# Kernel tuning notes

Hardware: AMD Instinct MI355X
Metric: run time of the kernel (lower is better)

The kernel has to match this reference:

```python
"""Hybrid decoder trunk: DEPTH layers, each with a parallel-head-group token-mixing sub-layer
(chunked causal gMLP spatial gating | differential attention | dilated sliding-window mixture |
Conformer convolution module) followed by a squared-ReLU MLP, both wrapped in sandwich RMSNorm.

Inputs:  x (BATCH, SEQ, D_MODEL) float32 plus per-layer parameters stacked on a leading DEPTH axis.
Output:  (BATCH, SEQ, D_MODEL).
"""
import jax, jax.numpy as jnp
from jax import lax
import numpy as np

D_MODEL = 2048
BATCH = 4
SEQ = 2048
DEPTH = 2

MIX_WIDTH = D_MODEL
N_MIXERS = 4
GROUP_WIDTH = MIX_WIDTH // N_MIXERS
GMLP_CHUNK = 128
GMLP_GROUPS = 8
GMLP_GROUP_DIM = GROUP_WIDTH // GMLP_GROUPS
DIFF_HEAD_DIM = 64
DIFF_HEADS = GROUP_WIDTH // (2 * DIFF_HEAD_DIM)
ATTN_BLOCK = 128
DIL_HEAD_DIM = 64
DIL_HEADS = GROUP_WIDTH // DIL_HEAD_DIM
DIL_PATTERNS = ((128, 1), (512, 4), (2048, 16))
CONV_WIDTH = 31
CONV_CH = GROUP_WIDTH
D_FF = 4 * D_MODEL
N_IN_SPLITS = 10
IN_WIDTH = N_IN_SPLITS * GROUP_WIDTH
N_ALIBI_HEADS = DIFF_HEADS + DIL_HEADS
NORM_EPS = 1e-6


def rmsnorm(x, g):
    xf = x.astype(jnp.float32)
    y = xf * lax.rsqrt(jnp.mean(xf * xf, axis=-1, keepdims=True) + NORM_EPS)
    return (y * g.astype(jnp.float32)).astype(x.dtype)


def layernorm_noparam(x):
    xf = x.astype(jnp.float32)
    mu = jnp.mean(xf, axis=-1, keepdims=True)
    xc = xf - mu
    y = xc * lax.rsqrt(jnp.mean(xc * xc, axis=-1, keepdims=True) + NORM_EPS)
    return y.astype(x.dtype)


def alibi_slopes():
    i = jnp.arange(1, N_ALIBI_HEADS + 1, dtype=jnp.float32)
    s = 2.0 ** (-8.0 * i / N_ALIBI_HEADS)
    diff_idx = np.arange(0, N_ALIBI_HEADS, 3)
    dil_idx = np.array([j for j in range(N_ALIBI_HEADS) if j % 3 != 0])
    return s[diff_idx], s[dil_idx]


def gmlp_mixer(u, v, w_s, b_s):
    B, S, _ = u.shape
    u = jax.nn.gelu(u)
    v = layernorm_noparam(jax.nn.gelu(v))
    nc = S // GMLP_CHUNK
    vc = v.reshape(B, nc, GMLP_CHUNK, GMLP_GROUPS, GMLP_GROUP_DIM)
    causal = jnp.tril(jnp.ones((GMLP_CHUNK, GMLP_CHUNK), dtype=bool))
    w = jnp.where(causal[None], w_s, jnp.zeros_like(w_s))
    z = jnp.einsum('gts,bcsgd->bctgd', w, vc) + b_s.T[None, None, :, :, None]
    return u * z.reshape(B, S, GROUP_WIDTH)


def diff_attention(q, k, v, lam, lam_init, subln_g, slopes):
    B, S = q.shape[:2]
    nb = S // ATTN_BLOCK
    scale = DIFF_HEAD_DIM ** -0.5
    key_pos = jnp.arange(S)
    qb = q.reshape(B, nb, ATTN_BLOCK, DIFF_HEADS, 2, DIFF_HEAD_DIM).transpose(1, 0, 2, 3, 4, 5)

    def block(args):
        qi, start = args
        s = jnp.einsum('bqhcd,bkhcd->bhcqk', qi, k).astype(jnp.float32) * scale
        dist = (start + jnp.arange(ATTN_BLOCK))[:, None] - key_pos[None, :]
        bias = -slopes[:, None, None, None] * dist.astype(jnp.float32)
        s = jnp.where(dist >= 0, s + bias, -jnp.inf)
        p = jax.nn.softmax(s, axis=-1)
        a = p[:, :, 0] - lam * p[:, :, 1]
        return jnp.einsum('bhqk,bkhe->bqhe', a.astype(v.dtype), v)

    o = lax.map(block, (qb, jnp.arange(nb) * ATTN_BLOCK))
    o = o.transpose(1, 0, 2, 3, 4).reshape(B, S, DIFF_HEADS, 2 * DIFF_HEAD_DIM)
    o = rmsnorm(o, subln_g) * (1.0 - lam_init)
    return o.reshape(B, S, GROUP_WIDTH)


def dilated_attention(q, k, v, slopes):
    B, S, H, dh = q.shape
    scale = dh ** -0.5
    results = []
    for window, dil in DIL_PATTERNS:
        n = window // dil
        seg = n * dil
        sp = -(-S // seg) * seg
        nb = sp // seg

        def to_classes(t):
            t = jnp.pad(t, ((0, 0), (0, sp - S), (0, 0), (0, 0)))
            t = t.reshape(B, sp // dil, dil, H, dh).transpose(0, 2, 3, 1, 4)
            return t.reshape(B, dil, H, nb, n, dh)

        def with_prev(t):
            prev = jnp.pad(t, ((0, 0), (0, 0), (0, 0), (1, 0), (0, 0), (0, 0)))[:, :, :, :-1]
            return jnp.concatenate([prev, t], axis=4)

        def from_classes(t):
            e = t.shape[-1]
            t = t.reshape(B, dil, H, sp // dil, e).transpose(0, 3, 1, 2, 4).reshape(B, sp, H, e)
            return t[:, :S]

        qc = to_classes(q)
        kb = with_prev(to_classes(k))
        vb = with_prev(to_classes(v))
        s = jnp.einsum('brhcqd,brhckd->brhcqk', qc, kb).astype(jnp.float32) * scale
        step = n + jnp.arange(n)[:, None] - jnp.arange(2 * n)[None, :]
        has_key = (jnp.arange(nb)[:, None, None] > 0) | (jnp.arange(2 * n)[None, None, :] >= n)
        valid = (step >= 0) & (step <= n) & has_key
        bias = -slopes[:, None, None, None] * (step * dil).astype(jnp.float32)
        s = jnp.where(valid, s + bias, -jnp.inf)
        m = jnp.max(s, axis=-1, keepdims=True)
        p = jnp.exp(s - m)
        l = jnp.sum(p, axis=-1, keepdims=True)
        o = jnp.einsum('brhcqk,brhckd->brhcqd', p.astype(v.dtype), vb).astype(jnp.float32)
        results.append((from_classes(m), from_classes(l), from_classes(o)))
    m_all = results[0][0]
    for m_i, _, _ in results[1:]:
        m_all = jnp.maximum(m_all, m_i)
    num = sum(jnp.exp(m_i - m_all) * o_i for m_i, _, o_i in results)
    den = sum(jnp.exp(m_i - m_all) * l_i for m_i, l_i, _ in results)
    return (num / den).astype(q.dtype).reshape(B, S, GROUP_WIDTH)


def conformer_conv(a, gate, w_dw, b_dw, norm_g):
    h = a * jax.nn.sigmoid(gate)
    h = lax.conv_general_dilated(
        h, w_dw[:, None, :].astype(h.dtype), window_strides=(1,), padding=[(CONV_WIDTH - 1, 0)],
        dimension_numbers=('NWC', 'WIO', 'NWC'), feature_group_count=CONV_CH)
    h = rmsnorm(h + b_dw, norm_g)
    return jax.nn.silu(h)


def setup_inputs(seed: int = 0) -> dict:
    key = jax.random.key(seed)
    ks = jax.random.split(key, 20)
    L, f32 = DEPTH, jnp.float32
    nrm = lambda k, shape, scale: jax.random.normal(k, shape, f32) * scale
    gain = lambda k, shape: 1.0 + 0.1 * jax.random.normal(k, shape, f32)
    return {
        "x": jax.random.normal(ks[0], (BATCH, SEQ, D_MODEL), f32),
        "g_mix_pre": gain(ks[1], (L, D_MODEL)),
        "g_mix_post": gain(ks[2], (L, D_MODEL)),
        "w_in": nrm(ks[3], (L, D_MODEL, IN_WIDTH), D_MODEL ** -0.5),
        "gmlp_w": nrm(ks[4], (L, GMLP_GROUPS, GMLP_CHUNK, GMLP_CHUNK), GMLP_CHUNK ** -0.5),
        "gmlp_b": gain(ks[5], (L, GMLP_GROUPS, GMLP_CHUNK)),
        "diff_lam": nrm(ks[6], (L, 4, DIFF_HEAD_DIM), 0.1),
        "diff_subln": gain(ks[7], (L, 2 * DIFF_HEAD_DIM)),
        "conv_w": nrm(ks[8], (L, CONV_WIDTH, CONV_CH), CONV_WIDTH ** -0.5),
        "conv_b": nrm(ks[9], (L, CONV_CH), 0.02),
        "conv_norm": gain(ks[10], (L, CONV_CH)),
        "w_out": nrm(ks[11], (L, MIX_WIDTH, D_MODEL), MIX_WIDTH ** -0.5),
        "g_ffn_pre": gain(ks[12], (L, D_MODEL)),
        "g_ffn_post": gain(ks[13], (L, D_MODEL)),
        "w_ff1": nrm(ks[14], (L, D_MODEL, D_FF), D_MODEL ** -0.5),
        "w_ff2": nrm(ks[15], (L, D_FF, D_MODEL), D_FF ** -0.5),
    }


def reference(x, g_mix_pre, g_mix_post, w_in, gmlp_w, gmlp_b, diff_lam, diff_subln,
              conv_w, conv_b, conv_norm, w_out, g_ffn_pre, g_ffn_post, w_ff1, w_ff2):
    B, S, _ = x.shape
    slopes_diff, slopes_dil = alibi_slopes()
    for li in range(DEPTH):
        h = rmsnorm(x, g_mix_pre[li])
        proj = jnp.einsum('bsd,de->bse', h, w_in[li])
        a_u, a_v, b_q, b_k, b_v, c_q, c_k, c_v, d_a, d_g = jnp.split(proj, N_IN_SPLITS, axis=-1)

        out_a = gmlp_mixer(a_u, a_v, gmlp_w[li], gmlp_b[li])

        lam_init = 0.8 - 0.6 * float(np.exp(-0.3 * li))
        lp = diff_lam[li].astype(jnp.float32)
        lam = jnp.exp(jnp.sum(lp[0] * lp[1])) - jnp.exp(jnp.sum(lp[2] * lp[3])) + lam_init
        out_b = diff_attention(
            b_q.reshape(B, S, DIFF_HEADS, 2, DIFF_HEAD_DIM),
            b_k.reshape(B, S, DIFF_HEADS, 2, DIFF_HEAD_DIM),
            b_v.reshape(B, S, DIFF_HEADS, 2 * DIFF_HEAD_DIM),
            lam, lam_init, diff_subln[li], slopes_diff)

        out_c = dilated_attention(
            c_q.reshape(B, S, DIL_HEADS, DIL_HEAD_DIM),
            c_k.reshape(B, S, DIL_HEADS, DIL_HEAD_DIM),
            c_v.reshape(B, S, DIL_HEADS, DIL_HEAD_DIM),
            slopes_dil)

        out_d = conformer_conv(d_a, d_g, conv_w[li], conv_b[li], conv_norm[li])

        mixed = jnp.concatenate([out_a, out_b, out_c, out_d], axis=-1)
        x = x + rmsnorm(jnp.einsum('bse,ed->bsd', mixed, w_out[li]), g_mix_post[li])

        h = rmsnorm(x, g_ffn_pre[li])
        f = jnp.square(jax.nn.relu(jnp.einsum('bsd,df->bsf', h, w_ff1[li])))
        x = x + rmsnorm(jnp.einsum('bsf,fd->bsd', f, w_ff2[li]), g_ffn_post[li])
    return x
```

## Files before the change

### kernel.hip

```cpp
#include <hip/hip_runtime.h>
#include <hip/hip_cooperative_groups.h>
#include <cstdio>
#include <cstdint>
namespace cg = cooperative_groups;

#ifndef REP_GMLP
#define REP_GMLP 1
#endif
#ifndef REP_DIFF
#define REP_DIFF 1
#endif
#ifndef REP_DIL
#define REP_DIL 1
#endif
#ifndef REP_CONV
#define REP_CONV 1
#endif
#ifndef GEMM_REPS
#define GEMM_REPS 1
#endif
#ifndef MK_N_LAUNCHES
#define MK_N_LAUNCHES 1
#endif

namespace pg8 {
#define PG8_LAS __attribute__((address_space(3)))
typedef unsigned short bf16_t;
typedef short bf16x8 __attribute__((ext_vector_type(8)));
typedef float f32x4 __attribute__((ext_vector_type(4)));
typedef unsigned u32x4 __attribute__((ext_vector_type(4)));
constexpr int BM = 256, BK = 64, HALF = 128, HTB = HALF * BK * 2  , STAGE_BYTES = 8 * HTB, NXCD = 8, WGM = 8;

__host__ __device__ __forceinline__ int lds_byte(int r, int c) { const int st = (r >> 4) * 2 + (c >> 5), rr = r & 15, cc = c & 31, ob = rr * 64 + cc * 2; return st * 1024 + (ob ^ (((ob >> 9) & 1) << 5)); }
__host__ __device__ __forceinline__ void stage_rc(int b, int& R, int& C) { const int st = b / 1024, sb = b % 1024, swz = sb ^ (((sb >> 9) & 1) << 5); R = (st >> 1) * 16 + swz / 64; C = (st & 1) * 32 + (swz % 64) / 2; }
__host__ __device__ __forceinline__ int perm32(int rho) { const int n = rho >> 4, i = rho & 15; return 8 * (i >> 2) + 4 * n + (i & 3); }

struct Unit { int pm, pn; };
struct Gemm { const bf16_t* A; const bf16_t* Bt; int M, N, K; };

struct StaticOrder {
    int nM, nN, nwg, G, c;
    __host__ __device__ void init(int M, int N, int G_, int c_) { nM = M / BM; nN = N / BM; nwg = nM * nN; G = G_; c = c_; }
    __host__ __device__ bool next(int i, Unit& u) const {
        const long L = (long)i * G + c; if (L >= nwg) return false;
        int wgid = (int)L; { const int q = nwg / NXCD, r = nwg % NXCD, xcd = wgid % NXCD, off = wgid / NXCD; wgid = (xcd < r ? xcd * (q + 1) : r * (q + 1) + (xcd - r) * q) + off; }
        const int nig = WGM * nN, gid = wgid / nig, fm = gid * WGM, gsz = (nM - fm) < WGM ? (nM - fm) : WGM;
        u.pm = fm + ((wgid % nig) % gsz); u.pn = (wgid % nig) / gsz; return true;
    }
    __device__ __forceinline__ void a_ready(const Unit&) const {}
    __device__ __forceinline__ void done(const Unit&) const {}
};

__device__ __forceinline__ unsigned cvt_pk_bf16(float lo, float hi) { unsigned r; asm volatile("v_cvt_pk_bf16_f32 %0, %1, %2" : "=v"(r) : "v"(lo), "v"(hi)); return r; }

struct EpiRowScaleBf16 {
    static constexpr bool PERM = true, AFTER_DRAIN = false;
    bf16_t* O; int ldc; const float* rinv; int act;
    __device__ __forceinline__ void operator()(const f32x4 (&acc)[2][2][4][2], const Unit& u, int wr, int wc, int fr, int fq) const {
        const int row0 = u.pm * BM + wr * 64 + fr; const int col0 = u.pn * BM + wc * 32 + 8 * fq;
#pragma unroll
        for (int ai = 0; ai < 2; ++ai)
#pragma unroll
            for (int m = 0; m < 4; ++m) { const int row = row0 + ai * HALF + m * 16; const float s = rinv[row]; bf16_t* rowp = O + (size_t)row * ldc + col0;
#pragma unroll
                for (int bj = 0; bj < 2; ++bj) { f32x4 v0 = acc[ai][bj][m][0] * s, v1 = acc[ai][bj][m][1] * s;
                    if (act) {
#pragma unroll
                        for (int e = 0; e < 4; ++e) { const float a = fmaxf(v0[e], 0.f), b = fmaxf(v1[e], 0.f); v0[e] = a * a; v1[e] = b * b; } }
                    u32x4 w; w.x = cvt_pk_bf16(v0[0], v0[1]); w.y = cvt_pk_bf16(v0[2], v0[3]); w.z = cvt_pk_bf16(v1[0], v1[1]); w.w = cvt_pk_bf16(v1[2], v1[3]);
                    *(u32x4*)(rowp + bj * HALF) = w; } }
    }
};
struct EpiF32Ssq {
    static constexpr bool PERM = false, AFTER_DRAIN = false;
    float* Y; int ldc; float* ssq;
    __device__ __forceinline__ void operator()(const f32x4 (&acc)[2][2][4][2], const Unit& u, int wr, int wc, int fr, int fq) const {
        const int row0 = u.pm * BM + wr * 64 + fr; const int col0 = u.pn * BM + wc * 32 + 4 * fq;
#pragma unroll
        for (int ai = 0; ai < 2; ++ai)
#pragma unroll
            for (int m = 0; m < 4; ++m) { const int row = row0 + ai * HALF + m * 16; float* rowp = Y + (size_t)row * ldc + col0; float s = 0.f;
#pragma unroll
                for (int bj = 0; bj < 2; ++bj)
#pragma unroll
                    for (int n = 0; n < 2; ++n) { const f32x4 v = acc[ai][bj][m][n]; s += (v[0] * v[0] + v[1] * v[1]) + (v[2] * v[2] + v[3] * v[3]); *(f32x4*)(rowp + bj * HALF + n * 16) = v; }
                s += __shfl_xor(s, 16); s += __shfl_xor(s, 32);
                if (fq == 0) ssq[(size_t)row * 32 + u.pn * 4 + wc] = s; }
    }
};

template <class Epi, class Sched, bool ALIGN_EPI = false, bool SP2 = false>
__device__ __forceinline__ void gemm_phase(PG8_LAS unsigned char* lds, const Gemm g, const Sched& S, const Epi& E, const int tid) {
    const int wid = __builtin_amdgcn_readfirstlane(tid >> 6), lane = tid & 63, wr = wid >> 2, wc = wid & 3, fr = lane & 15, fq = lane >> 4;
    const int K = g.K, nt = K / BK;
    unsigned voffA[2], voffB[2];
#pragma unroll
    for (int i = 0; i < 2; ++i) { int R, C; stage_rc(tid * 16 + i * 8192, R, C); const int Rb = Epi::PERM ? ((R & ~31) + perm32(R & 31)) : R;
        voffA[i] = (unsigned)(R * K + C) * 2u; voffB[i] = (unsigned)(Rb * K + C) * 2u; }
    const size_t kstep = (size_t)(BK * 2);
    const size_t hstep = (size_t)HALF * K * 2;
    const size_t tstep = 2 * hstep;
    const unsigned ldsw = (unsigned)wid * 1024u;
    const int aoff = lds_byte(wr * 64 + fr, fq * 8), boff = lds_byte(wc * 32 + fr, fq * 8);
#define PG8_SA(b, h) (((b) * 2 + (h)) * HTB)
#define PG8_SB(b, h) ((4 + (b) * 2 + (h)) * HTB)
#define PG8_STAGE(bufoff, gbase, voff) do { _Pragma("unroll") for (int _i = 0; _i < 2; ++_i) \
        __builtin_amdgcn_global_load_lds((const unsigned*)((const char*)(gbase) + (voff)[_i]), (PG8_LAS unsigned*)(lds + (bufoff) + ldsw + _i * 8192), 16, 0, 0); } while (0)
#define PG8_LDA(dst, b, h) do { _Pragma("unroll") for (int m = 0; m < 4; ++m) _Pragma("unroll") for (int k = 0; k < 2; ++k) dst[m][k] = *(const PG8_LAS bf16x8*)(lds + PG8_SA(b, h) + aoff + m * 2048 + k * 1024); } while (0)
#define PG8_LDB(dst, b, h) do { _Pragma("unroll") for (int n = 0; n < 2; ++n) _Pragma("unroll") for (int k = 0; k < 2; ++k) dst[n][k] = *(const PG8_LAS bf16x8*)(lds + PG8_SB(b, h) + boff + n * 2048 + k * 1024); } while (0)
#define PG8_MMA(ai, bj, At, Bt) do { __builtin_amdgcn_s_setprio(1); _Pragma("unroll") for (int m = 0; m < 4; ++m) _Pragma("unroll") for (int n = 0; n < 2; ++n) _Pragma("unroll") for (int k = 0; k < 2; ++k) \
        acc[ai][bj][m][n] = __builtin_amdgcn_mfma_f32_16x16x32_bf16(Bt[n][k], At[m][k], acc[ai][bj][m][n], 0, 0, 0); __builtin_amdgcn_s_setprio(0); } while (0)
#define PG8_WAIT_V(n) asm volatile("s_waitcnt vmcnt(" #n ")" ::: "memory")
#define PG8_WAIT_L(n) asm volatile("s_waitcnt lgkmcnt(" #n ")" ::: "memory")
#define PG8_BAR __builtin_amdgcn_s_barrier()
#define PG8_SCHED __builtin_amdgcn_sched_barrier(0)
    Unit cur, nxt; int ui = 0;
    if (!S.next(0, cur)) return;
    f32x4 acc[2][2][4][2];
#pragma unroll
    for (int a = 0; a < 2; ++a)
#pragma unroll
        for (int b = 0; b < 2; ++b)
#pragma unroll
            for (int m = 0; m < 4; ++m)
#pragma unroll
                for (int n = 0; n < 2; ++n) acc[a][b][m][n] = (f32x4){0.f, 0.f, 0.f, 0.f};
    bf16x8 At[4][2], B0[2][2], B1[2][2];
    const char* cA = (const char*)g.A + (size_t)cur.pm * tstep; const char* cB = (const char*)g.Bt + (size_t)cur.pn * tstep;
    S.a_ready(cur);
    if constexpr (SP2) {
        PG8_STAGE(PG8_SB(0, 0), cB, voffB); PG8_STAGE(PG8_SB(0, 1), cB + hstep, voffB); PG8_STAGE(PG8_SA(0, 0), cA, voffA); PG8_STAGE(PG8_SA(0, 1), cA + hstep, voffA);
        if (wr == 1) PG8_BAR;
        PG8_WAIT_V(2); PG8_BAR;
        PG8_STAGE(PG8_SB(1, 0), cB + kstep, voffB); PG8_STAGE(PG8_SA(1, 0), cA + kstep, voffA); PG8_STAGE(PG8_SB(1, 1), cB + hstep + kstep, voffB);
        PG8_WAIT_V(6); PG8_BAR;
    } else {
        PG8_STAGE(PG8_SB(0, 0), cB, voffB); PG8_STAGE(PG8_SA(0, 0), cA, voffA); PG8_STAGE(PG8_SB(0, 1), cB + hstep, voffB); PG8_STAGE(PG8_SA(0, 1), cA + hstep, voffA);
        if (wr == 1) PG8_BAR;
        PG8_WAIT_V(4); PG8_BAR;
        PG8_STAGE(PG8_SB(1, 0), cB + kstep, voffB); PG8_STAGE(PG8_SA(1, 0), cA + kstep, voffA); PG8_STAGE(PG8_SB(1, 1), cB + hstep + kstep, voffB);
        PG8_WAIT_V(6); PG8_BAR;
    }
    for (;;) {
        const bool has_next = S.next(ui + 1, nxt);
        const char* nA = has_next ? (const char*)g.A + (size_t)nxt.pm * tstep : cA; const char* nB = has_next ? (const char*)g.Bt + (size_t)nxt.pn * tstep : cB;
        for (int t = 0; t < nt; t += 2) {
            const bool last = (t == nt - 2);
            const char* a1 = cA + (size_t)(t + 1) * kstep;
            const char* a2 = last ? nA : cA + (size_t)(t + 2) * kstep; const char* b2 = last ? nB : cB + (size_t)(t + 2) * kstep;
            const char* a3 = a2 + kstep; const char* b3 = b2 + kstep;
            if (last && has_next) S.a_ready(nxt);
            if constexpr (SP2) {
            PG8_LDB(B0, 0, 0); PG8_LDB(B1, 0, 1); PG8_SCHED; PG8_LDA(At, 0, 0); PG8_STAGE(PG8_SA(1, 1), a1 + hstep, voffA);
            PG8_WAIT_V(8); PG8_WAIT_L(0); PG8_BAR; PG8_MMA(0, 0, At, B0); PG8_MMA(0, 1, At, B1); PG8_BAR; PG8_SCHED;
            PG8_LDA(At, 0, 1); PG8_STAGE(PG8_SB(0, 0), b2, voffB); PG8_STAGE(PG8_SB(0, 1), b2 + hstep, voffB); PG8_STAGE(PG8_SA(0, 0), a2, voffA);
            PG8_WAIT_V(8); PG8_WAIT_L(0); PG8_BAR; PG8_MMA(1, 0, At, B0); PG8_MMA(1, 1, At, B1); PG8_BAR; PG8_SCHED;
            PG8_LDB(B0, 1, 0); PG8_LDB(B1, 1, 1); PG8_SCHED; PG8_LDA(At, 1, 0); PG8_STAGE(PG8_SA(0, 1), a2 + hstep, voffA);
            PG8_WAIT_V(8); PG8_WAIT_L(0); PG8_BAR; PG8_MMA(0, 0, At, B0); PG8_MMA(0, 1, At, B1); PG8_BAR; PG8_SCHED;
            PG8_LDA(At, 1, 1); PG8_STAGE(PG8_SB(1, 0), b3, voffB); PG8_STAGE(PG8_SB(1, 1), b3 + hstep, voffB); PG8_STAGE(PG8_SA(1, 0), a3, voffA);
            PG8_WAIT_V(8); PG8_WAIT_L(0); PG8_BAR; PG8_MMA(1, 0, At, B0); PG8_MMA(1, 1, At, B1); PG8_BAR; PG8_SCHED;
            } else {
            PG8_LDB(B0, 0, 0); PG8_SCHED; PG8_LDA(At, 0, 0); PG8_STAGE(PG8_SA(1, 1), a1 + hstep, voffA);
            PG8_WAIT_L(8); PG8_BAR; PG8_WAIT_L(0); PG8_MMA(0, 0, At, B0); PG8_BAR; PG8_SCHED;
            PG8_LDB(B1, 0, 1); PG8_STAGE(PG8_SB(0, 0), b2, voffB);
            PG8_BAR; PG8_WAIT_L(0); PG8_MMA(0, 1, At, B1); PG8_BAR;
            PG8_LDA(At, 0, 1); PG8_STAGE(PG8_SA(0, 0), a2, voffA);
            PG8_BAR; PG8_WAIT_L(0); PG8_MMA(1, 0, At, B0); PG8_BAR; PG8_SCHED;
            PG8_STAGE(PG8_SB(0, 1), b2 + hstep, voffB);
            PG8_WAIT_V(6); PG8_BAR; PG8_MMA(1, 1, At, B1); PG8_BAR;
            PG8_LDB(B0, 1, 0); PG8_SCHED; PG8_LDA(At, 1, 0); PG8_STAGE(PG8_SA(0, 1), a2 + hstep, voffA);
            PG8_WAIT_L(8); PG8_BAR; PG8_WAIT_L(0); PG8_MMA(0, 0, At, B0); PG8_BAR; PG8_SCHED;
            PG8_LDB(B1, 1, 1); PG8_STAGE(PG8_SB(1, 0), b3, voffB);
            PG8_BAR; PG8_WAIT_L(0); PG8_MMA(0, 1, At, B1); PG8_BAR;
            PG8_LDA(At, 1, 1); PG8_STAGE(PG8_SA(1, 0), a3, voffA);
            PG8_BAR; PG8_WAIT_L(0); PG8_MMA(1, 0, At, B0); PG8_BAR; PG8_SCHED;
            PG8_STAGE(PG8_SB(1, 1), b3 + hstep, voffB);
            PG8_WAIT_V(6); PG8_BAR; PG8_MMA(1, 1, At, B1); PG8_BAR;
            }
        }
        if constexpr (ALIGN_EPI) { if (wr == 0) PG8_BAR; }
        if constexpr (!Epi::AFTER_DRAIN) { E(acc, cur, wr, wc, fr, fq); S.done(cur); }
        if (!has_next) break;
#pragma unroll
        for (int a = 0; a < 2; ++a)
#pragma unroll
            for (int b = 0; b < 2; ++b)
#pragma unroll
                for (int m = 0; m < 4; ++m)
#pragma unroll
                    for (int n = 0; n < 2; ++n) acc[a][b][m][n] = (f32x4){0.f, 0.f, 0.f, 0.f};
        cur = nxt; cA = nA; cB = nB; ++ui;
        if constexpr (ALIGN_EPI) { if (wr == 1) PG8_BAR; }
    }
    PG8_WAIT_V(0);
    if constexpr (!ALIGN_EPI) { if (wr == 0) PG8_BAR; }
    PG8_BAR;
#undef PG8_SA
#undef PG8_SB
#undef PG8_STAGE
#undef PG8_LDA
#undef PG8_LDB
#undef PG8_MMA
#undef PG8_WAIT_V
#undef PG8_WAIT_L
#undef PG8_BAR
#undef PG8_SCHED
}
}

constexpr int NWAVES = 8;
constexpr int N_LAUNCHES = MK_N_LAUNCHES;
constexpr int DEPTH = 2, NB = 4, SEQ = 2048, DM = 2048, M = NB * SEQ, INW = 5120, DFF = 8192;
constexpr int NPHASE = 1 + 7 * DEPTH;
constexpr float NORM_EPS = 1e-6f;
constexpr float LOG2E = 1.4426950408889634f;
constexpr int C_AU = 0, C_AV = 512, C_BQ = 1024, C_BK = 1536, C_BV = 2048, C_CQ = 2560, C_CK = 3072, C_CV = 3584, C_DA = 4096, C_DG = 4608;

constexpr size_t MiB = 1u << 20;
constexpr size_t WS_RINV = 1 * MiB, WS_SSQ = 2 * MiB;
constexpr size_t WS_W = 4 * MiB, W_LAYER = 92 * MiB, W_IN = 0, W_OUT = 20 * MiB, W_FF1 = 28 * MiB, W_FF2 = 60 * MiB;
constexpr size_t WS_XB = 188 * MiB;
constexpr size_t WS_R = 220 * MiB, R_PROJ = 0, R_MIXED = 80 * MiB, R_Y1 = 112 * MiB, R_F = 0, R_Y2 = 128 * MiB;
constexpr size_t WS_END = 412 * MiB;

constexpr int RING_BYTES = 131072;
constexpr int LDS_BYTES = 147456;

#define LAS __attribute__((address_space(3)))
typedef unsigned short bf16;
typedef unsigned v4u __attribute__((ext_vector_type(4)));
typedef float f32x4 __attribute__((ext_vector_type(4)));
#define LDS_WAIT() asm volatile("s_waitcnt lgkmcnt(0)" ::: "memory")

__device__ __forceinline__ unsigned f2bf(float f) { unsigned u = __builtin_bit_cast(unsigned, f); return (u + 0x7fffu + ((u >> 16) & 1u)) >> 16; }
__device__ __forceinline__ unsigned pk2(float lo, float hi) { return f2bf(lo) | (f2bf(hi) << 16); }
__device__ __forceinline__ float bf_lo(unsigned u) { return __uint_as_float(u << 16); }
__device__ __forceinline__ float bf_hi(unsigned u) { return __uint_as_float(u & 0xffff0000u); }
__device__ __forceinline__ float bf1(bf16 h) { return __uint_as_float(((unsigned)h) << 16); }
__device__ __forceinline__ float wave_sum(float v) {
#pragma unroll
    for (int o = 1; o < 64; o <<= 1) v += __shfl_xor(v, o);
    return v;
}
__device__ __forceinline__ float gelu_tanh(float x) { const float z = 0.7978845608028654f * (x + 0.044715f * x * x * x); return x / (1.f + __expf(-2.f * z)); }
__device__ __forceinline__ float sigmoidf_(float x) { return 1.f / (1.f + __expf(-x)); }

struct Args { const float* in[16]; float* out; unsigned char* ws; int ph_lo, ph_hi; };

struct Ctx {
    int tid, lane, wave, G, blk;
    LAS unsigned char* lds;
};

__device__ __forceinline__ void p0_transpose_item(const float* W, int K, int N, bf16* WT, const float* gk, LAS float* scr, int item, int lane) {
    const int nblk = N / 32, kb = item / nblk, nb = item % nblk, k0 = 64 * kb, n0 = 32 * nb;
#pragma unroll 8
    for (int i = 0; i < 32; ++i) { const int kk = 2 * i + (lane >> 5); const float sc = gk ? gk[k0 + kk] : 1.f; scr[kk * 33 + (lane & 31)] = W[(size_t)(k0 + kk) * N + n0 + (lane & 31)] * sc; }
    LDS_WAIT(); asm volatile("" ::: "memory");
    const int c = lane & 7;
#pragma unroll
    for (int j = 0; j < 4; ++j) { const int n = (lane >> 3) + 8 * j; const LAS float* s = scr + (8 * c) * 33 + n;
        v4u o; o.x = pk2(s[0 * 33], s[1 * 33]); o.y = pk2(s[2 * 33], s[3 * 33]); o.z = pk2(s[4 * 33], s[5 * 33]); o.w = pk2(s[6 * 33], s[7 * 33]);
        *(v4u*)(WT + (size_t)(n0 + n) * K + k0 + 8 * c) = o; }
    LDS_WAIT(); asm volatile("" ::: "memory");
}

__device__ __forceinline__ void p0_prologue(const Ctx& C, const Args& a) {
    LAS float* scr = (LAS float*)(C.lds + C.wave * 16384);
    const int gw = C.blk * NWAVES + C.wave, NGW = C.G * NWAVES;
    constexpr int I_IN = (DM / 64) * (INW / 32), I_OUT = (DM / 64) * (DM / 32), I_F1 = (DM / 64) * (DFF / 32), I_F2 = (DFF / 64) * (DM / 32);
    constexpr int PER_LAYER = I_IN + I_OUT + I_F1 + I_F2;
    for (int it = gw; it < DEPTH * PER_LAYER; it += NGW) {
        const int li = it / PER_LAYER; int r = it % PER_LAYER;
        unsigned char* wb = a.ws + WS_W + (size_t)li * W_LAYER;
        if (r < I_IN) { p0_transpose_item(a.in[3] + (size_t)li * DM * INW, DM, INW, (bf16*)(wb + W_IN), a.in[1] + li * DM, scr, r, C.lane); continue; } r -= I_IN;
        if (r < I_OUT) { p0_transpose_item(a.in[11] + (size_t)li * DM * DM, DM, DM, (bf16*)(wb + W_OUT), nullptr, scr, r, C.lane); continue; } r -= I_OUT;
        if (r < I_F1) { p0_transpose_item(a.in[14] + (size_t)li * DM * DFF, DM, DFF, (bf16*)(wb + W_FF1), a.in[12] + li * DM, scr, r, C.lane); continue; } r -= I_F1;
        p0_transpose_item(a.in[15] + (size_t)li * DFF * DM, DFF, DM, (bf16*)(wb + W_FF2), nullptr, scr, r, C.lane);
    }
    if (C.blk == 0 && C.tid < 64 * DEPTH) ((unsigned*)a.ws)[C.tid] = 0u;
    const float* x = a.in[0]; bf16* xb = (bf16*)(a.ws + WS_XB); float* rinv = (float*)(a.ws + WS_RINV);
    for (int m = gw; m < M; m += NGW) {
        const f32x4* xr = (const f32x4*)(x + (size_t)m * DM) + C.lane; unsigned long long* o8 = (unsigned long long*)(xb + (size_t)m * DM) + C.lane; float s = 0.f;
#pragma unroll
        for (int j = 0; j < 8; ++j) { const f32x4 v = xr[64 * j]; s += (v.x * v.x + v.y * v.y) + (v.z * v.z + v.w * v.w);
            o8[64 * j] = (unsigned long long)pk2(v.x, v.y) | ((unsigned long long)pk2(v.z, v.w) << 32); }
        s = wave_sum(s);
        if (C.lane == 0) rinv[m] = 1.f / sqrtf(s * (1.f / DM) + NORM_EPS);
    }
}

__device__ __forceinline__ void resid_phase(const Ctx& C, const Args& a, const float* xold, const float* y, const float* g) {
    const int gw = C.blk * NWAVES + C.wave, NGW = C.G * NWAVES;
    const float* ssq = (const float*)(a.ws + WS_SSQ); bf16* xb = (bf16*)(a.ws + WS_XB); float* rinv = (float*)(a.ws + WS_RINV);
    for (int m = gw; m < M; m += NGW) {
        float p = (C.lane < 32) ? ssq[(size_t)m * 32 + C.lane] : 0.f; p = wave_sum(p);
        const float rs = 1.f / sqrtf(p * (1.f / DM) + NORM_EPS);
        const f32x4* xr = (const f32x4*)(xold + (size_t)m * DM) + C.lane; const f32x4* yr = (const f32x4*)(y + (size_t)m * DM) + C.lane; const f32x4* gr = (const f32x4*)g + C.lane;
        f32x4* orow = (f32x4*)(a.out + (size_t)m * DM) + C.lane; unsigned long long* o8 = (unsigned long long*)(xb + (size_t)m * DM) + C.lane; float s = 0.f;
#pragma unroll
        for (int j = 0; j < 8; ++j) { const f32x4 xv = xr[64 * j], yv = yr[64 * j], gv = gr[64 * j]; const f32x4 v = xv + yv * rs * gv;
            s += (v.x * v.x + v.y * v.y) + (v.z * v.z + v.w * v.w); orow[64 * j] = v;
            o8[64 * j] = (unsigned long long)pk2(v.x, v.y) | ((unsigned long long)pk2(v.z, v.w) << 32); }
        s = wave_sum(s);
        if (C.lane == 0) rinv[m] = 1.f / sqrtf(s * (1.f / DM) + NORM_EPS);
    }
}

__device__ __forceinline__ void att_key(const bf16* kp, const bf16* vp, float bias2, const float (&q)[64], float& m, float& l, float (&o)[64]) {
    float s = 0.f;
#pragma unroll
    for (int c = 0; c < 8; ++c) { const uint4 kk = ((const uint4*)kp)[c];
        s += q[8 * c + 0] * bf_lo(kk.x) + q[8 * c + 1] * bf_hi(kk.x) + q[8 * c + 2] * bf_lo(kk.y) + q[8 * c + 3] * bf_hi(kk.y)
           + q[8 * c + 4] * bf_lo(kk.z) + q[8 * c + 5] * bf_hi(kk.z) + q[8 * c + 6] * bf_lo(kk.w) + q[8 * c + 7] * bf_hi(kk.w); }
    s += bias2;
    if (s > m) { const float al = __builtin_amdgcn_exp2f(m - s); l *= al;
#pragma unroll
        for (int d = 0; d < 64; ++d) o[d] *= al;
        m = s; }
    const float p = __builtin_amdgcn_exp2f(s - m);
    l += p;
#pragma unroll
    for (int c = 0; c < 8; ++c) { const uint4 vv = ((const uint4*)vp)[c];
        o[8 * c + 0] += p * bf_lo(vv.x); o[8 * c + 1] += p * bf_hi(vv.x); o[8 * c + 2] += p * bf_lo(vv.y); o[8 * c + 3] += p * bf_hi(vv.y);
        o[8 * c + 4] += p * bf_lo(vv.z); o[8 * c + 5] += p * bf_hi(vv.z); o[8 * c + 6] += p * bf_lo(vv.w); o[8 * c + 7] += p * bf_hi(vv.w); }
}
__device__ __forceinline__ void load_q64(const bf16* qp, float sc, float (&q)[64]) {
#pragma unroll
    for (int c = 0; c < 8; ++c) { const uint4 qq = ((const uint4*)qp)[c];
        q[8 * c + 0] = sc * bf_lo(qq.x); q[8 * c + 1] = sc * bf_hi(qq.x); q[8 * c + 2] = sc * bf_lo(qq.y); q[8 * c + 3] = sc * bf_hi(qq.y);
        q[8 * c + 4] = sc * bf_lo(qq.z); q[8 * c + 5] = sc * bf_hi(qq.z); q[8 * c + 6] = sc * bf_lo(qq.w); q[8 * c + 7] = sc * bf_hi(qq.w); }
}
__device__ __forceinline__ void store64_bf16(bf16* op, const float (&o)[64]) {
#pragma unroll
    for (int c = 0; c < 8; ++c) { v4u w; w.x = pk2(o[8 * c + 0], o[8 * c + 1]); w.y = pk2(o[8 * c + 2], o[8 * c + 3]); w.z = pk2(o[8 * c + 4], o[8 * c + 5]); w.w = pk2(o[8 * c + 6], o[8 * c + 7]);
        ((v4u*)op)[c] = w; }
}

typedef float f32x16 __attribute__((ext_vector_type(16)));
typedef short v4i16_t __attribute__((ext_vector_type(4)));
typedef short bf16x8_t __attribute__((ext_vector_type(8)));
constexpr int D_KRS = 272, D_VRS = 320, D_KB = 64 * D_KRS, D_VB = 64 * D_VRS;
constexpr int D_K0 = 0, D_K1 = D_KB, D_V0 = 2 * D_KB, D_V1 = 2 * D_KB + D_VB;
__device__ __forceinline__ unsigned cvtpk(float lo, float hi) { unsigned r; asm volatile("v_cvt_pk_bf16_f32 %0, %1, %2" : "=v"(r) : "v"(lo), "v"(hi)); return r; }
__device__ __forceinline__ v4i16_t tr_read(LAS unsigned char* p) { return __builtin_amdgcn_ds_read_tr16_b64_v4i16((LAS v4i16_t*)p); }

__device__ __forceinline__ void diff_unit(const Ctx& C, const Args& a, int li, int bh, int qblk, float lam, float lam_init) {
    const bf16* proj = (const bf16*)(a.ws + WS_R + R_PROJ); bf16* mixed = (bf16*)(a.ws + WS_R + R_MIXED);
    const int b = bh >> 2, h = bh & 3;
    const int lane = C.lane, r32 = lane & 31, hi = lane >> 5, map = C.wave >> 2, sl = C.wave & 3;
    const int qw0 = qblk * 128 + 32 * sl, qpos = qw0 + r32;
    const bf16* kvbase = proj + (size_t)b * SEQ * INW;
    LAS unsigned char* lds = C.lds;
    bf16x8_t qf[4];
    { const bf16* qp = kvbase + (size_t)qpos * INW + C_BQ + h * 128 + map * 64 + 8 * hi;
#pragma unroll
      for (int d0 = 0; d0 < 4; ++d0) qf[d0] = *(const bf16x8_t*)(qp + 16 * d0); }
    const float slope2 = exp2f(-8.f * (float)(3 * h + 1) / 12.f) * LOG2E; const float C2 = 0.125f * LOG2E;
    f32x16 O[4];
#pragma unroll
    for (int i = 0; i < 4; ++i)
#pragma unroll
        for (int r = 0; r < 16; ++r) O[i][r] = 0.f;
    float m = -INFINITY, l = 0.f;
    const int NT = 2 * qblk + 2;
    v4u kreg[2], vreg[2];
#define D_GLOAD(t) do { _Pragma("unroll") for (int i_ = 0; i_ < 2; ++i_) { const int id_ = C.tid + 512 * i_, row_ = id_ >> 4, ch_ = id_ & 15; \
        const bf16* rp_ = kvbase + (size_t)((t) * 64 + row_) * INW + h * 128 + ch_ * 8; kreg[i_] = *(const v4u*)(rp_ + C_BK); vreg[i_] = *(const v4u*)(rp_ + C_BV); } } while (0)
#define D_LSTORE(buf) do { _Pragma("unroll") for (int i_ = 0; i_ < 2; ++i_) { const int id_ = C.tid + 512 * i_, row_ = id_ >> 4, ch_ = id_ & 15; \
        *(LAS v4u*)(lds + ((buf) ? D_K1 : D_K0) + row_ * D_KRS + ch_ * 16) = kreg[i_]; *(LAS v4u*)(lds + ((buf) ? D_V1 : D_V0) + row_ * D_VRS + ch_ * 16) = vreg[i_]; } } while (0)
    D_GLOAD(0); D_LSTORE(0);
    __syncthreads();
    const int koff = r32 * D_KRS + map * 128 + hi * 16;
    const int voff = (4 * hi + ((lane & 15) >> 2)) * D_VRS + (16 * ((lane >> 4) & 1) + 4 * (lane & 3)) * 2;
    for (int t = 0; t < NT; ++t) {
        const int buf = t & 1;
        if (t + 1 < NT) D_GLOAD(t + 1);
        const int k0 = t * 64;
        if (k0 <= qw0 + 31) {
            LAS unsigned char* kb_ = lds + (buf ? D_K1 : D_K0) + koff; LAS unsigned char* vb_ = lds + (buf ? D_V1 : D_V0) + voff;
            f32x16 p0, p1;
#pragma unroll
            for (int r = 0; r < 16; ++r) { p0[r] = 0.f; p1[r] = 0.f; }
#pragma unroll
            for (int d0 = 0; d0 < 4; ++d0) { const bf16x8_t kf0 = *(LAS bf16x8_t*)(kb_ + d0 * 32), kf1 = *(LAS bf16x8_t*)(kb_ + 32 * D_KRS + d0 * 32);
                p0 = __builtin_amdgcn_mfma_f32_32x32x16_bf16(kf0, qf[d0], p0, 0, 0, 0); p1 = __builtin_amdgcn_mfma_f32_32x32x16_bf16(kf1, qf[d0], p1, 0, 0, 0); }
            const float bb = slope2 * (float)(k0 + 4 * hi - qpos);
#pragma unroll
            for (int r = 0; r < 16; ++r) { const int c = (r & 3) + 8 * (r >> 2); p0[r] = fmaf(p0[r], C2, bb + slope2 * (float)c); p1[r] = fmaf(p1[r], C2, bb + slope2 * (float)(c + 32)); }
            if (k0 + 63 > qw0) {
#pragma unroll
                for (int r = 0; r < 16; ++r) { const int kp = k0 + 4 * hi + (r & 3) + 8 * (r >> 2); if (kp > qpos) p0[r] = -INFINITY; if (kp + 32 > qpos) p1[r] = -INFINITY; }
            }
            float tmax = fmaxf(p0[0], p1[0]);
#pragma unroll
            for (int r = 1; r < 16; ++r) tmax = fmaxf(tmax, fmaxf(p0[r], p1[r]));
            tmax = fmaxf(tmax, __shfl_xor(tmax, 32));
            const float mn = fmaxf(m, tmax), al = __builtin_amdgcn_exp2f(m - mn); m = mn;
            float rs = 0.f;
#pragma unroll
            for (int r = 0; r < 16; ++r) { p0[r] = __builtin_amdgcn_exp2f(p0[r] - mn); p1[r] = __builtin_amdgcn_exp2f(p1[r] - mn); rs += p0[r] + p1[r]; }
            l = l * al + rs;
#pragma unroll
            for (int i = 0; i < 4; ++i)
#pragma unroll
                for (int r = 0; r < 16; ++r) O[i][r] *= al;
            bf16x8_t pb[4];
            { v4u w;
              w.x = cvtpk(p0[0], p0[1]); w.y = cvtpk(p0[2], p0[3]); w.z = cvtpk(p0[4], p0[5]); w.w = cvtpk(p0[6], p0[7]); pb[0] = __builtin_bit_cast(bf16x8_t, w);
              w.x = cvtpk(p0[8], p0[9]); w.y = cvtpk(p0[10], p0[11]); w.z = cvtpk(p0[12], p0[13]); w.w = cvtpk(p0[14], p0[15]); pb[1] = __builtin_bit_cast(bf16x8_t, w);
              w.x = cvtpk(p1[0], p1[1]); w.y = cvtpk(p1[2], p1[3]); w.z = cvtpk(p1[4], p1[5]); w.w = cvtpk(p1[6], p1[7]); pb[2] = __builtin_bit_cast(bf16x8_t, w);
              w.x = cvtpk(p1[8], p1[9]); w.y = cvtpk(p1[10], p1[11]); w.z = cvtpk(p1[12], p1[13]); w.w = cvtpk(p1[14], p1[15]); pb[3] = __builtin_bit_cast(bf16x8_t, w); }
#pragma unroll
            for (int ks = 0; ks < 4; ++ks)
#pragma unroll
                for (int i = 0; i < 4; ++i) { LAS unsigned char* vp = vb_ + (16 * ks) * D_VRS + i * 64;
                    const v4i16_t t0 = tr_read(vp), t1 = tr_read(vp + 8 * D_VRS);
                    const bf16x8_t vf = (bf16x8_t){t0[0], t0[1], t0[2], t0[3], t1[0], t1[1], t1[2], t1[3]};
                    O[i] = __builtin_amdgcn_mfma_f32_32x32x16_bf16(vf, pb[ks], O[i], 0, 0, 0); }
        }
        if (t + 1 < NT) D_LSTORE(buf ^ 1);
        __syncthreads();
    }
#undef D_GLOAD
#undef D_LSTORE
    l += __shfl_xor(l, 32);
    { const float inv = 1.f / l;
#pragma unroll
      for (int i = 0; i < 4; ++i)
#pragma unroll
          for (int r = 0; r < 16; ++r) O[i][r] *= inv; }
    LAS float* X = (LAS float*)lds;
    if (map == 1) {
#pragma unroll
        for (int i = 0; i < 4; ++i)
#pragma unroll
            for (int r = 0; r < 16; ++r) X[(sl * 64 + i * 16 + r) * 64 + lane] = O[i][r];
    }
    __syncthreads();
    if (map == 0) {
        float ss = 0.f;
#pragma unroll
        for (int i = 0; i < 4; ++i)
#pragma unroll
            for (int r = 0; r < 16; ++r) { const float o = O[i][r] - lam * X[(sl * 64 + i * 16 + r) * 64 + lane]; O[i][r] = o; ss += o * o; }
        ss += __shfl_xor(ss, 32);
        const float rr = (1.f - lam_init) / sqrtf(ss * (1.f / 128.f) + NORM_EPS);
        const float* sg = a.in[7] + li * 128;
        bf16* orow = mixed + ((size_t)b * SEQ + qpos) * DM + 512 + h * 128;
#pragma unroll
        for (int i = 0; i < 4; ++i)
#pragma unroll
            for (int g = 0; g < 4; ++g) { const int d = i * 32 + 8 * g + 4 * hi; const f32x4 gv = *(const f32x4*)(sg + d);
                uint2 wv; wv.x = pk2(O[i][4 * g] * rr * gv.x, O[i][4 * g + 1] * rr * gv.y); wv.y = pk2(O[i][4 * g + 2] * rr * gv.z, O[i][4 * g + 3] * rr * gv.w);
                *(uint2*)(orow + d) = wv; }
    }
    __syncthreads();
}

constexpr int DL_VRS = 192, DL_VST = 32 * DL_VRS;
constexpr size_t DP_O = 0, DP_M = 32 * MiB, DP_L = 33 * MiB;
__device__ __forceinline__ void dil_tile(const Ctx& C, const bf16* kvb, int dil, int rc, int J0, float slope2, LAS unsigned char* vst, float& m, float& l, f32x16 (&O)[2]) {
    const int lane = C.lane, r32 = lane & 31, hi = lane >> 5;
    const int J = J0 + r32; const size_t t = (size_t)dil * J + rc;
    bf16x8_t qf[4];
#pragma unroll
    for (int d0 = 0; d0 < 4; ++d0) qf[d0] = *(const bf16x8_t*)(kvb + t * INW + C_CQ + 16 * d0 + 8 * hi);
    m = -INFINITY; l = 0.f;
#pragma unroll
    for (int i = 0; i < 2; ++i)
#pragma unroll
        for (int r = 0; r < 16; ++r) O[i][r] = 0.f;
    const int c_hi = J0 >> 5; const int c_lo = (c_hi - 4 < 0) ? 0 : c_hi - 4;
    const float sd2 = slope2 * (float)dil, C2 = 0.125f * LOG2E;
    const int voff = (4 * hi + ((lane & 15) >> 2)) * DL_VRS + (16 * ((lane >> 4) & 1) + 4 * (lane & 3)) * 2;
    bf16x8_t kf[4]; v4u vr[4];
#define DL_LOADKV(c) do { const bf16* kp_ = kvb + ((size_t)dil * (32 * (c) + r32) + rc) * INW + C_CK + 8 * hi; \
        _Pragma("unroll") for (int d0 = 0; d0 < 4; ++d0) kf[d0] = *(const bf16x8_t*)(kp_ + 16 * d0); \
        _Pragma("unroll") for (int i_ = 0; i_ < 4; ++i_) { const int p_ = lane + 64 * i_; vr[i_] = *(const v4u*)(kvb + ((size_t)dil * (32 * (c) + (p_ >> 3)) + rc) * INW + C_CV + (p_ & 7) * 8); } } while (0)
    DL_LOADKV(c_lo);
    for (int c = c_lo; c <= c_hi; ++c) {
        bf16x8_t kc[4]; v4u vc[4];
#pragma unroll
        for (int i = 0; i < 4; ++i) { kc[i] = kf[i]; vc[i] = vr[i]; }
        if (c < c_hi) DL_LOADKV(c + 1);
#pragma unroll
        for (int i = 0; i < 4; ++i) { const int p_ = lane + 64 * i; *(LAS v4u*)(vst + (p_ >> 3) * DL_VRS + (p_ & 7) * 16) = vc[i]; }
        f32x16 p;
#pragma unroll
        for (int r = 0; r < 16; ++r) p[r] = 0.f;
#pragma unroll
        for (int d0 = 0; d0 < 4; ++d0) p = __builtin_amdgcn_mfma_f32_32x32x16_bf16(kc[d0], qf[d0], p, 0, 0, 0);
        const int jb = 32 * c + 4 * hi;
        const float bb = sd2 * (float)(jb - J);
#pragma unroll
        for (int r = 0; r < 16; ++r) p[r] = fmaf(p[r], C2, bb + sd2 * (float)((r & 3) + 8 * (r >> 2)));
        if (c == c_hi) {
#pragma unroll
            for (int r = 0; r < 16; ++r) if (jb + (r & 3) + 8 * (r >> 2) > J) p[r] = -INFINITY;
        }
        if (c == c_hi - 4) {
#pragma unroll
            for (int r = 0; r < 16; ++r) if (jb + (r & 3) + 8 * (r >> 2) < J - 128) p[r] = -INFINITY;
        }
        float tmax = p[0];
#pragma unroll
        for (int r = 1; r < 16; ++r) tmax = fmaxf(tmax, p[r]);
        tmax = fmaxf(tmax, __shfl_xor(tmax, 32));
        const float mn = fmaxf(m, tmax), al = __builtin_amdgcn_exp2f(m - mn); m = mn;
        float rs = 0.f;
#pragma unroll
        for (int r = 0; r < 16; ++r) { p[r] = __builtin_amdgcn_exp2f(p[r] - mn); rs += p[r]; }
        l = l * al + rs;
#pragma unroll
        for (int i = 0; i < 2; ++i)
#pragma unroll
            for (int r = 0; r < 16; ++r) O[i][r] *= al;
        bf16x8_t pb[2];
        { v4u w;
          w.x = cvtpk(p[0], p[1]); w.y = cvtpk(p[2], p[3]); w.z = cvtpk(p[4], p[5]); w.w = cvtpk(p[6], p[7]); pb[0] = __builtin_bit_cast(bf16x8_t, w);
          w.x = cvtpk(p[8], p[9]); w.y = cvtpk(p[10], p[11]); w.z = cvtpk(p[12], p[13]); w.w = cvtpk(p[14], p[15]); pb[1] = __builtin_bit_cast(bf16x8_t, w); }
        asm volatile("s_waitcnt lgkmcnt(0)" ::: "memory");
#pragma unroll
        for (int ks = 0; ks < 2; ++ks)
#pragma unroll
            for (int i = 0; i < 2; ++i) { LAS unsigned char* vp = vst + voff + (16 * ks) * DL_VRS + i * 64;
                const v4i16_t t0 = tr_read(vp), t1 = tr_read(vp + 8 * DL_VRS);
                const bf16x8_t vf = (bf16x8_t){t0[0], t0[1], t0[2], t0[3], t1[0], t1[1], t1[2], t1[3]};
                O[i] = __builtin_amdgcn_mfma_f32_32x32x16_bf16(vf, pb[ks], O[i], 0, 0, 0); }
        asm volatile("s_waitcnt lgkmcnt(0)" ::: "memory");
    }
#undef DL_LOADKV
    l += __shfl_xor(l, 32);
}
__device__ __forceinline__ void dil_unit(const Ctx& C, const Args& a, int b, int h, int seg) {
    const bf16* proj = (const bf16*)(a.ws + WS_R + R_PROJ); bf16* mixed = (bf16*)(a.ws + WS_R + R_MIXED);
    unsigned char* part = a.ws + WS_R + R_Y1;
    float* PO = (float*)(part + DP_O); float* PM = (float*)(part + DP_M); float* PL = (float*)(part + DP_L);
    const bf16* kvb = proj + (size_t)b * SEQ * INW + h * 64;
    const int lane = C.lane, r32 = lane & 31, hi = lane >> 5;
    const int sidx = 3 * (h >> 1) + 1 + (h & 1);
    const float slope2 = exp2f(-8.f * (float)(sidx + 1) / 12.f) * LOG2E;
    LAS unsigned char* vst = C.lds + C.wave * DL_VST;
    const size_t qbase = (size_t)(b * 8 + h) * SEQ;
    float m, l; f32x16 O[2];
#pragma unroll 1
    for (int i = 0; i < 4; ++i) { const int tl = C.wave * 4 + i, pat = tl >> 4, k = tl & 15;
        const int dil = pat ? 4 : 1, rc = pat ? (k >> 2) : 0, J0 = pat ? (128 * seg + 32 * (k & 3)) : (512 * seg + 32 * k);
        dil_tile(C, kvb, dil, rc, J0, slope2, vst, m, l, O);
        const size_t idx = (size_t)pat * 65536 + qbase + (size_t)dil * (J0 + r32) + rc;
#pragma unroll
        for (int ii = 0; ii < 2; ++ii)
#pragma unroll
            for (int g = 0; g < 4; ++g) *(f32x4*)(PO + idx * 64 + ii * 32 + 8 * g + 4 * hi) = (f32x4){O[ii][4 * g], O[ii][4 * g + 1], O[ii][4 * g + 2], O[ii][4 * g + 3]};
        if (hi == 0) { PM[idx] = m; PL[idx] = l; } }
    __syncthreads();
#pragma unroll 1
    for (int i = 0; i < 2; ++i) { const int rc = C.wave * 2 + i, J0 = 32 * seg;
        dil_tile(C, kvb, 16, rc, J0, slope2, vst, m, l, O);
        const size_t t = (size_t)16 * (J0 + r32) + rc, i1 = qbase + t, i2 = 65536 + qbase + t;
        const float m1 = PM[i1], l1 = PL[i1], m2 = PM[i2], l2 = PL[i2];
        const float mx = fmaxf(m, fmaxf(m1, m2));
        const float w3 = __builtin_amdgcn_exp2f(m - mx), w1 = __builtin_amdgcn_exp2f(m1 - mx), w2 = __builtin_amdgcn_exp2f(m2 - mx);
        const float inv = 1.f / (w3 * l + w1 * l1 + w2 * l2);
        bf16* orow = mixed + ((size_t)b * SEQ + t) * DM + 1024 + h * 64;
#pragma unroll
        for (int ii = 0; ii < 2; ++ii)
#pragma unroll
            for (int g = 0; g < 4; ++g) { const int d = ii * 32 + 8 * g + 4 * hi; const f32x4 o1 = *(const f32x4*)(PO + i1 * 64 + d), o2 = *(const f32x4*)(PO + i2 * 64 + d);
                const float v0 = (w3 * O[ii][4 * g] + w1 * o1.x + w2 * o2.x) * inv, v1 = (w3 * O[ii][4 * g + 1] + w1 * o1.y + w2 * o2.y) * inv;
                const float v2 = (w3 * O[ii][4 * g + 2] + w1 * o1.z + w2 * o2.z) * inv, v3 = (w3 * O[ii][4 * g + 3] + w1 * o1.w + w2 * o2.w) * inv;
                uint2 wv; wv.x = pk2(v0, v1); wv.y = pk2(v2, v3); *(uint2*)(orow + d) = wv; } }
    __syncthreads();
}

constexpr int G_VRS = 1088;
__device__ __forceinline__ void gmlp_unit(const Ctx& C, const Args& a, int li, int unit) {
    const bf16* proj = (const bf16*)(a.ws + WS_R + R_PROJ); bf16* mixed = (bf16*)(a.ws + WS_R + R_MIXED);
    const size_t row0 = (size_t)unit * 128;
    LAS unsigned char* vn = C.lds;
    const int lane = C.lane, r32 = lane & 31, hi = lane >> 5;
#pragma unroll 4
    for (int tt = 0; tt < 16; ++tt) { const int t = C.wave * 16 + tt;
        const v4u vv = *(const v4u*)(proj + (row0 + t) * INW + C_AV + lane * 8);
        float v[8] = {bf_lo(vv.x), bf_hi(vv.x), bf_lo(vv.y), bf_hi(vv.y), bf_lo(vv.z), bf_hi(vv.z), bf_lo(vv.w), bf_hi(vv.w)}; float s = 0.f;
#pragma unroll
        for (int e = 0; e < 8; ++e) { v[e] = gelu_tanh(v[e]); s += v[e]; }
        const float mean = wave_sum(s) * (1.f / 512.f); float s2 = 0.f;
#pragma unroll
        for (int e = 0; e < 8; ++e) { v[e] -= mean; s2 += v[e] * v[e]; }
        const float rstd = 1.f / sqrtf(wave_sum(s2) * (1.f / 512.f) + NORM_EPS);
        v4u w; w.x = pk2(v[0] * rstd, v[1] * rstd); w.y = pk2(v[2] * rstd, v[3] * rstd); w.z = pk2(v[4] * rstd, v[5] * rstd); w.w = pk2(v[6] * rstd, v[7] * rstd);
        *(LAS v4u*)(vn + t * G_VRS + lane * 16) = w; }
    __syncthreads();
    const int g = C.wave;
    const float* W = a.in[4] + ((size_t)li * 8 + g) * 128 * 128; const float* bs = a.in[5] + ((size_t)li * 8 + g) * 128;
    const int aoff = (8 * hi + ((lane & 15) >> 2)) * G_VRS + (g * 64 + 16 * ((lane >> 4) & 1) + 4 * (lane & 3)) * 2;
#pragma unroll 1
    for (int tb = 0; tb < 4; ++tb) {
        f32x16 acc[2];
#pragma unroll
        for (int i = 0; i < 2; ++i)
#pragma unroll
            for (int r = 0; r < 16; ++r) acc[i][r] = 0.f;
        const int t = tb * 32 + r32;
        const float* wrow = W + t * 128 + 8 * hi;
#pragma unroll 2
        for (int ks = 0; ks <= 2 * tb + 1; ++ks) { const int s0 = 16 * ks, sb = s0 + 8 * hi;
            const f32x4 w0 = *(const f32x4*)(wrow + s0), w1 = *(const f32x4*)(wrow + s0 + 4);
            float wv[8] = {w0.x, w0.y, w0.z, w0.w, w1.x, w1.y, w1.z, w1.w};
#pragma unroll
            for (int j = 0; j < 8; ++j) if (sb + j > t) wv[j] = 0.f;
            v4u wp; wp.x = cvtpk(wv[0], wv[1]); wp.y = cvtpk(wv[2], wv[3]); wp.z = cvtpk(wv[4], wv[5]); wp.w = cvtpk(wv[6], wv[7]);
            const bf16x8_t bfrag = __builtin_bit_cast(bf16x8_t, wp);
#pragma unroll
            for (int i = 0; i < 2; ++i) { LAS unsigned char* vp = vn + aoff + s0 * G_VRS + i * 64;
                const v4i16_t t0 = tr_read(vp), t1 = tr_read(vp + 4 * G_VRS);
                const bf16x8_t af = (bf16x8_t){t0[0], t0[1], t0[2], t0[3], t1[0], t1[1], t1[2], t1[3]};
                acc[i] = __builtin_amdgcn_mfma_f32_32x32x16_bf16(af, bfrag, acc[i], 0, 0, 0); } }
        const float bt = bs[t];
        const bf16* urow = proj + (row0 + t) * INW + C_AU + g * 64; bf16* orow = mixed + (row0 + t) * DM + g * 64;
#pragma unroll
        for (int i = 0; i < 2; ++i)
#pragma unroll
            for (int gq = 0; gq < 4; ++gq) { const int d = i * 32 + 8 * gq + 4 * hi; const uint2 uu = *(const uint2*)(urow + d);
                const float u0 = gelu_tanh(bf_lo(uu.x)), u1 = gelu_tanh(bf_hi(uu.x)), u2 = gelu_tanh(bf_lo(uu.y)), u3 = gelu_tanh(bf_hi(uu.y));
                uint2 wv2; wv2.x = pk2(u0 * (acc[i][4 * gq] + bt), u1 * (acc[i][4 * gq + 1] + bt)); wv2.y = pk2(u2 * (acc[i][4 * gq + 2] + bt), u3 * (acc[i][4 * gq + 3] + bt));
                *(uint2*)(orow + d) = wv2; }
    }
    __syncthreads();
}

__device__ __forceinline__ void conv_unit(const Ctx& C, const Args& a, int li, int unit) {
    const bf16* proj = (const bf16*)(a.ws + WS_R + R_PROJ); bf16* mixed = (bf16*)(a.ws + WS_R + R_MIXED);
    const int b = unit >> 6, t0 = (unit & 63) * 32, c = C.tid;
    LAS float* hs = (LAS float*)C.lds;
    const float* cw = a.in[8] + (size_t)li * 31 * 512;
#pragma unroll
    for (int k = 0; k < 8; ++k) { const int i = C.wave + 8 * k; const int s = t0 - 30 + i;
        if (i < 62) { float hv[8];
#pragma unroll
            for (int e = 0; e < 8; ++e) hv[e] = 0.f;
            if (s >= 0) { const bf16* pr = proj + ((size_t)b * SEQ + s) * INW + C.lane * 8; const v4u av = *(const v4u*)(pr + C_DA), gv = *(const v4u*)(pr + C_DG);
                hv[0] = bf_lo(av.x) * sigmoidf_(bf_lo(gv.x)); hv[1] = bf_hi(av.x) * sigmoidf_(bf_hi(gv.x)); hv[2] = bf_lo(av.y) * sigmoidf_(bf_lo(gv.y)); hv[3] = bf_hi(av.y) * sigmoidf_(bf_hi(gv.y));
                hv[4] = bf_lo(av.z) * sigmoidf_(bf_lo(gv.z)); hv[5] = bf_hi(av.z) * sigmoidf_(bf_hi(gv.z)); hv[6] = bf_lo(av.w) * sigmoidf_(bf_lo(gv.w)); hv[7] = bf_hi(av.w) * sigmoidf_(bf_hi(gv.w)); }
            *(LAS f32x4*)(hs + i * 512 + C.lane * 8) = (f32x4){hv[0], hv[1], hv[2], hv[3]}; *(LAS f32x4*)(hs + i * 512 + C.lane * 8 + 4) = (f32x4){hv[4], hv[5], hv[6], hv[7]}; } }
    float w[31];
#pragma unroll
    for (int k = 0; k < 31; ++k) w[k] = cw[k * 512 + c];
    const float bd = a.in[9][li * 512 + c];
    __syncthreads();
#pragma unroll 1
    for (int j = 0; j < 32; ++j) { float acc = bd;
#pragma unroll
        for (int k = 0; k < 31; ++k) acc += w[k] * hs[(j + k) * 512 + c];
        hs[j * 512 + c] = acc; }
    __syncthreads();
    const float* ng = a.in[10] + li * 512 + C.lane * 8;
#pragma unroll 1
    for (int jj = 0; jj < 4; ++jj) { const int j = C.wave * 4 + jj; float v[8]; float ss = 0.f;
#pragma unroll
        for (int e = 0; e < 8; ++e) { v[e] = hs[j * 512 + C.lane * 8 + e]; ss += v[e] * v[e]; }
        const float r = 1.f / sqrtf(wave_sum(ss) * (1.f / 512.f) + NORM_EPS);
#pragma unroll
        for (int e = 0; e < 8; ++e) { const float hn = v[e] * r * ng[e]; v[e] = hn * sigmoidf_(hn); }
        v4u wv; wv.x = pk2(v[0], v[1]); wv.y = pk2(v[2], v[3]); wv.z = pk2(v[4], v[5]); wv.w = pk2(v[6], v[7]);
        *(v4u*)(mixed + ((size_t)b * SEQ + t0 + j) * DM + 1536 + C.lane * 8) = wv; }
    __syncthreads();
}

#define LAUNDER(Cn, Cs) Ctx Cn = Cs; { int t_ = Cs.tid; asm volatile("" : "+v"(t_)); Cn.tid = t_; Cn.lane = t_ & 63; }
__device__ __forceinline__ int next_item(const Ctx& C, unsigned* ctr) {
    volatile LAS unsigned* word = (volatile LAS unsigned*)(C.lds + LDS_BYTES - 16);
    __syncthreads();
    if (C.tid == 0) *word = atomicAdd(ctr, 1u);
    __syncthreads();
    return (int)*word;
}
__device__ __forceinline__ void mixer_phase(const Ctx& C0, const Args& a, int li, int qsel = 0) {
    const float* lp = a.in[6] + li * 256;
    const float d01 = wave_sum(lp[C0.lane] * lp[64 + C0.lane]), d23 = wave_sum(lp[128 + C0.lane] * lp[192 + C0.lane]);
    const float lam_init = 0.8f - 0.6f * expf(-0.3f * (float)li);
    const float lam = expf(d01) - expf(d23) + lam_init;
    unsigned* ctr = (unsigned*)a.ws + 64 * li + 32 * qsel;
    for (;;) {
        int it = next_item(C0, ctr);
        if (it >= 64 + 256 + 128 + 256) break;
        Ctx C = C0; { int t_ = C0.tid; asm volatile("" : "+v"(t_)); C.tid = t_; C.lane = t_ & 63; }
        if (it < 64) { for (int rp_ = 0; rp_ < REP_GMLP; ++rp_) { LAUNDER(Cr, C); gmlp_unit(Cr, a, li, it); } continue; } it -= 64;
        if (it < 256) { for (int rp_ = 0; rp_ < REP_DIFF; ++rp_) { LAUNDER(Cr, C); diff_unit(Cr, a, li, it & 15, 15 - (it >> 4), lam, lam_init); } continue; } it -= 256;
        if (it < 128) { for (int rp_ = 0; rp_ < REP_DIL; ++rp_) { LAUNDER(Cr, C); dil_unit(Cr, a, it >> 5, (it >> 2) & 7, it & 3); } continue; } it -= 128;
        for (int rp_ = 0; rp_ < REP_CONV; ++rp_) { LAUNDER(Cr, C); conv_unit(Cr, a, li, it); }
    }
}

#define XB_TMO      128
#define XB_XCNT(j)  (256  + 64 * (j))
#define XB_XSUB(j)  (1280 + 64 * (j))
#define XB_XGEN(j)  (2304 + 64 * (j))
#define XB_TOP      3328
#define XB_TOPGEN   3392
#define XCD_BAR_WORDS 3456
#define XB_SPIN_CAP (1u << 18)
__device__ __forceinline__ unsigned xb_ld(unsigned* p)              { return __hip_atomic_load(p, __ATOMIC_RELAXED, __HIP_MEMORY_SCOPE_AGENT); }
__device__ __forceinline__ unsigned xb_add(unsigned* p, unsigned v) { return __hip_atomic_fetch_add(p, v, __ATOMIC_RELAXED, __HIP_MEMORY_SCOPE_AGENT); }
__device__ __forceinline__ unsigned xb_xcc_id() { return (unsigned)__builtin_amdgcn_s_getreg((3 << 11) | 20) & 0xFu; }
#define XB_SPIN(cond, bar) do { unsigned _sp = 0; while (cond) { __builtin_amdgcn_s_sleep(1); \
    if ((++_sp & 255u) == 0u) { if (xb_ld(&(bar)[XB_TMO])) break; if (_sp > XB_SPIN_CAP) { atomicAdd(&(bar)[XB_TMO], 1u); break; } } } } while (0)
struct XcdBarrier { unsigned* bar; unsigned x; volatile LAS unsigned* st; };
__device__ __forceinline__ XcdBarrier xcd_barrier_post(unsigned* bar, volatile LAS unsigned* st) {
    XcdBarrier b; b.bar = bar; b.x = xb_xcc_id(); b.st = st;
    if (threadIdx.x == 0) (void)xb_add(&bar[XB_XCNT(b.x)], 1u);
    return b;
}
__device__ __forceinline__ void xcd_barrier_complete(unsigned* bar, unsigned x, unsigned& nloc, unsigned& nx) {
    const unsigned G = gridDim.x * gridDim.y * gridDim.z;
    unsigned sum, cnt, mine, sp = 0u;
    for (;;) {
        sum = 0u; cnt = 0u; mine = 0u;
#pragma unroll
        for (unsigned j = 0; j < 16; ++j) { const unsigned c = xb_ld(&bar[XB_XCNT(j)]); sum += c; cnt += (c > 0u) ? 1u : 0u; mine = (j == x) ? c : mine; }
        if (sum == G) break;
        __builtin_amdgcn_s_sleep(1);
        if ((++sp & 255u) == 0u) { if (xb_ld(&bar[XB_TMO])) break; if (sp > XB_SPIN_CAP) { atomicAdd(&bar[XB_TMO], 1u); break; } }
    }
    nloc = mine > 0u ? mine : 1u; nx = cnt > 0u ? cnt : 1u;
}
__device__ __forceinline__ void xcd_barrier(const XcdBarrier& b) {
    asm volatile("s_waitcnt vmcnt(0)" ::: "memory");
    __syncthreads();
    if (threadIdx.x == 0) {
        unsigned* bar = b.bar;
        __builtin_amdgcn_s_waitcnt(0);
        unsigned nloc = b.st[0], nx = b.st[1];
        if (nloc == 0u) { xcd_barrier_complete(bar, b.x, nloc, nx); b.st[0] = nloc; b.st[1] = nx; }
        const unsigned old = xb_add(&bar[XB_XSUB(b.x)], 1u);
        const unsigned gen = old / nloc;
        if (old + 1u == (gen + 1u) * nloc) {
            __builtin_amdgcn_fence(__ATOMIC_RELEASE, "agent");
            asm volatile("s_waitcnt vmcnt(0)" ::: "memory");
            const unsigned og = xb_add(&bar[XB_TOP], 1u);
            const unsigned tg = og / nx;
            if (og + 1u == (tg + 1u) * nx) xb_add(&bar[XB_TOPGEN], 1u);
            else XB_SPIN(xb_ld(&bar[XB_TOPGEN]) == tg, bar);
            __builtin_amdgcn_fence(__ATOMIC_ACQUIRE, "agent");
            xb_add(&bar[XB_XGEN(b.x)], 1u);
            asm volatile("s_waitcnt vmcnt(0)" ::: "memory");
        } else {
            XB_SPIN(xb_ld(&bar[XB_XGEN(b.x)]) == gen, bar);
            __builtin_amdgcn_fence(__ATOMIC_ACQUIRE, "agent");
            asm volatile("s_waitcnt vmcnt(0)" ::: "memory");
        }
    }
    __syncthreads();
}
constexpr size_t WS_BAR = 65536;
constexpr size_t CTL_ZERO_BYTES = 131072;

__global__ void __launch_bounds__(NWAVES * 64, 2) mk_fwd(Args args) {
    extern __shared__ __attribute__((aligned(16))) unsigned char lds[];
    Ctx C; C.tid = threadIdx.x; C.lane = C.tid & 63; C.wave = __builtin_amdgcn_readfirstlane(C.tid >> 6); C.G = gridDim.x; C.blk = blockIdx.x; C.lds = (LAS unsigned char*)lds;
    const int lo = args.ph_lo, hi = args.ph_hi;
    unsigned char* ws = args.ws;
    float* rinv = (float*)(ws + WS_RINV); float* ssq = (float*)(ws + WS_SSQ);
    bf16* xb = (bf16*)(ws + WS_XB); bf16* proj = (bf16*)(ws + WS_R + R_PROJ); bf16* mixed = (bf16*)(ws + WS_R + R_MIXED);
    float* y1 = (float*)(ws + WS_R + R_Y1); float* y2 = (float*)(ws + WS_R + R_Y2); bf16* fb = (bf16*)(ws + WS_R + R_F);
#define IN(k) (lo <= (k) && (k) < hi)
    { volatile LAS unsigned* st_ = (volatile LAS unsigned*)((LAS unsigned char*)lds + LDS_BYTES - 32); if (threadIdx.x < 2) st_[threadIdx.x] = 0u; }
    __syncthreads();
    const XcdBarrier xbar = xcd_barrier_post((unsigned*)(ws + WS_BAR), (volatile LAS unsigned*)((LAS unsigned char*)lds + LDS_BYTES - 32));
#define SEAM(k) do { if (IN(k) && IN((k) + 1)) { if ((k) == 0) cg::this_grid().sync(); else xcd_barrier(xbar); } } while (0)
    if (IN(0)) { p0_prologue(C, args); }
    SEAM(0);
    for (int li = 0; li < DEPTH; ++li) {
        const int p = 1 + 7 * li;
        unsigned char* wb = ws + WS_W + (size_t)li * W_LAYER;
        asm volatile("" : "+s"(wb), "+s"(xb), "+s"(proj), "+s"(mixed), "+s"(y1), "+s"(y2), "+s"(fb), "+s"(rinv), "+s"(ssq));
        Ctx Cl; { int t_ = threadIdx.x, b_ = blockIdx.x, g_ = gridDim.x; asm volatile("" : "+v"(t_), "+s"(b_), "+s"(g_));
            Cl.tid = t_; Cl.lane = t_ & 63; Cl.wave = __builtin_amdgcn_readfirstlane(t_ >> 6); Cl.G = g_; Cl.blk = b_; Cl.lds = (LAS unsigned char*)lds; }
        if (IN(p + 0)) {
            pg8::Gemm g{xb, (const bf16*)(wb + W_IN), M, INW, DM}; pg8::StaticOrder S; S.init(M, INW, Cl.G, Cl.blk);
            pg8::EpiRowScaleBf16 E{proj, INW, rinv, 0};
            for (int rep_ = 0; rep_ < GEMM_REPS; ++rep_) { int t2_ = Cl.tid; asm volatile("" : "+v"(t2_)); pg8::gemm_phase<pg8::EpiRowScaleBf16, pg8::StaticOrder, true, true>(Cl.lds, g, S, E, t2_); }
        }
        SEAM(p + 0);
        if (IN(p + 1)) { mixer_phase(Cl, args, li);
#ifdef PROBE_MIX2
            cg::this_grid().sync(); mixer_phase(Cl, args, li, 1);
#endif
        }
        SEAM(p + 1);
        if (IN(p + 2)) {
            pg8::Gemm g{mixed, (const bf16*)(wb + W_OUT), M, DM, DM}; pg8::StaticOrder S; S.init(M, DM, Cl.G, Cl.blk);
            pg8::EpiF32Ssq E{y1, DM, ssq};
            for (int rep_ = 0; rep_ < GEMM_REPS; ++rep_) { int t2_ = Cl.tid; asm volatile("" : "+v"(t2_)); pg8::gemm_phase<pg8::EpiF32Ssq, pg8::StaticOrder, true, true>(Cl.lds, g, S, E, t2_); }
        }
        SEAM(p + 2);
        if (IN(p + 3)) { resid_phase(Cl, args, li == 0 ? args.in[0] : args.out, y1, args.in[2] + li * DM); }
        SEAM(p + 3);
        if (IN(p + 4)) {
            pg8::Gemm g{xb, (const bf16*)(wb + W_FF1), M, DFF, DM}; pg8::StaticOrder S; S.init(M, DFF, Cl.G, Cl.blk);
            pg8::EpiRowScaleBf16 E{fb, DFF, rinv, 1};
            for (int rep_ = 0; rep_ < GEMM_REPS; ++rep_) { int t2_ = Cl.tid; asm volatile("" : "+v"(t2_)); pg8::gemm_phase<pg8::EpiRowScaleBf16, pg8::StaticOrder, true, true>(Cl.lds, g, S, E, t2_); }
        }
        SEAM(p + 4);
        if (IN(p + 5)) {
            pg8::Gemm g{fb, (const bf16*)(wb + W_FF2), M, DM, DFF}; pg8::StaticOrder S; S.init(M, DM, Cl.G, Cl.blk);
            pg8::EpiF32Ssq E{y2, DM, ssq};
            for (int rep_ = 0; rep_ < GEMM_REPS; ++rep_) { int t2_ = Cl.tid; asm volatile("" : "+v"(t2_)); pg8::gemm_phase<pg8::EpiF32Ssq, pg8::StaticOrder, true, true>(Cl.lds, g, S, E, t2_); }
        }
        SEAM(p + 5);
        if (IN(p + 6)) { resid_phase(Cl, args, args.out, y2, args.in[13] + li * DM); }
        SEAM(p + 6);
    }
#undef IN
#undef SEAM
}

extern "C" void kernel_launch(void* const* d_in, const int* in_sizes, int n_in, void* d_out, int out_size, void* d_ws, size_t ws_size, hipStream_t stream) {
    static int grid = 0;
    if (grid == 0) {
        if (n_in != 16 || in_sizes[0] != M * DM || out_size != M * DM || ws_size < WS_END) { fprintf(stderr, "kernel_launch: unexpected shapes (n_in %d, in0 %d, out %d, ws %zu); nothing launched\n", n_in, n_in > 0 ? in_sizes[0] : -1, out_size, ws_size); grid = -1; return; }
        int dev = 0, cus = 0, per_cu = 0;
        if (hipGetDevice(&dev) != hipSuccess || hipDeviceGetAttribute(&cus, hipDeviceAttributeMultiprocessorCount, dev) != hipSuccess) { grid = -1; return; }
        if (hipFuncSetAttribute((const void*)mk_fwd, hipFuncAttributeMaxDynamicSharedMemorySize, LDS_BYTES) != hipSuccess) { fprintf(stderr, "kernel_launch: hipFuncSetAttribute failed\n"); grid = -1; return; }
        if (hipOccupancyMaxActiveBlocksPerMultiprocessor(&per_cu, (const void*)mk_fwd, NWAVES * 64, LDS_BYTES) != hipSuccess || per_cu < 1) { fprintf(stderr, "kernel_launch: occupancy query says %d\n", per_cu); per_cu = 1; }
        (void)hipGetLastError();
        grid = cus;
    }
    if (grid < 0) return;
    if (hipMemsetAsync(d_ws, 0, CTL_ZERO_BYTES, stream) != hipSuccess) { fprintf(stderr, "kernel_launch: hipMemsetAsync failed\n"); return; }
    Args a{};
    for (int i = 0; i < 16; ++i) a.in[i] = (const float*)d_in[i];
    a.out = (float*)d_out; a.ws = (unsigned char*)d_ws;
    if (N_LAUNCHES == 1) {
        a.ph_lo = 0; a.ph_hi = NPHASE;
        void* kargs[] = {&a};
        hipError_t e = hipLaunchCooperativeKernel((const void*)mk_fwd, dim3(grid), dim3(NWAVES * 64), kargs, LDS_BYTES, stream);
        if (e != hipSuccess) fprintf(stderr, "kernel_launch: cooperative launch failed: %s (grid %d)\n", hipGetErrorString(e), grid);
    } else {
        for (int k = 0; k < NPHASE; ++k) {
            a.ph_lo = k; a.ph_hi = k + 1;
            hipLaunchKernelGGL(mk_fwd, dim3(grid), dim3(NWAVES * 64), LDS_BYTES, stream, a);
        }
    }
}
```

Before: 2.055 ms.

## Store GEMM outputs and residual stream in bf16, retune mixers and transposes

The out-projection and FF2 GEMM epilogues now write bf16 instead of fp32. The residual phase reads the bf16 residual stream and writes fp32 output only on the last layer, which cuts global memory traffic in the residual and epilogue phases. Several unrelated changes ride along: a 64x64 weight-transpose tile with vectorised loads, software-pipelined V transpose reads in differential attention, finer dilated-attention work units with dilated items scheduled first, unrolled gMLP weight prefetch, and a grid-sync choice in the seam macro. Keeping the residual in bf16 across layers adds rounding error compared with the fp32 reference.

```diff
diff --git a/kernel.hip b/kernel.hip
--- a/kernel.hip
+++ b/kernel.hip
@@ -71,19 +71,20 @@
                     *(u32x4*)(rowp + bj * HALF) = w; } }
     }
 };
-struct EpiF32Ssq {
-    static constexpr bool PERM = false, AFTER_DRAIN = false;
-    float* Y; int ldc; float* ssq;
+struct EpiBf16Ssq {
+    static constexpr bool PERM = true, AFTER_DRAIN = false;
+    bf16_t* Y; int ldc; float* ssq;
     __device__ __forceinline__ void operator()(const f32x4 (&acc)[2][2][4][2], const Unit& u, int wr, int wc, int fr, int fq) const {
-        const int row0 = u.pm * BM + wr * 64 + fr; const int col0 = u.pn * BM + wc * 32 + 4 * fq;
+        const int row0 = u.pm * BM + wr * 64 + fr; const int col0 = u.pn * BM + wc * 32 + 8 * fq;
 #pragma unroll
         for (int ai = 0; ai < 2; ++ai)
 #pragma unroll
-            for (int m = 0; m < 4; ++m) { const int row = row0 + ai * HALF + m * 16; float* rowp = Y + (size_t)row * ldc + col0; float s = 0.f;
-#pragma unroll
-                for (int bj = 0; bj < 2; ++bj)
-#pragma unroll
-                    for (int n = 0; n < 2; ++n) { const f32x4 v = acc[ai][bj][m][n]; s += (v[0] * v[0] + v[1] * v[1]) + (v[2] * v[2] + v[3] * v[3]); *(f32x4*)(rowp + bj * HALF + n * 16) = v; }
+            for (int m = 0; m < 4; ++m) { const int row = row0 + ai * HALF + m * 16; bf16_t* rowp = Y + (size_t)row * ldc + col0; float s = 0.f;
+#pragma unroll
+                for (int bj = 0; bj < 2; ++bj) { const f32x4 v0 = acc[ai][bj][m][0], v1 = acc[ai][bj][m][1];
+                    s += (v0[0] * v0[0] + v0[1] * v0[1]) + (v0[2] * v0[2] + v0[3] * v0[3]) + (v1[0] * v1[0] + v1[1] * v1[1]) + (v1[2] * v1[2] + v1[3] * v1[3]);
+                    u32x4 w; w.x = cvt_pk_bf16(v0[0], v0[1]); w.y = cvt_pk_bf16(v0[2], v0[3]); w.z = cvt_pk_bf16(v1[0], v1[1]); w.w = cvt_pk_bf16(v1[2], v1[3]);
+                    *(u32x4*)(rowp + bj * HALF) = w; }
                 s += __shfl_xor(s, 16); s += __shfl_xor(s, 32);
                 if (fq == 0) ssq[(size_t)row * 32 + u.pn * 4 + wc] = s; }
     }
@@ -253,22 +254,28 @@
 };
 
 __device__ __forceinline__ void p0_transpose_item(const float* W, int K, int N, bf16* WT, const float* gk, LAS float* scr, int item, int lane) {
-    const int nblk = N / 32, kb = item / nblk, nb = item % nblk, k0 = 64 * kb, n0 = 32 * nb;
-#pragma unroll 8
-    for (int i = 0; i < 32; ++i) { const int kk = 2 * i + (lane >> 5); const float sc = gk ? gk[k0 + kk] : 1.f; scr[kk * 33 + (lane & 31)] = W[(size_t)(k0 + kk) * N + n0 + (lane & 31)] * sc; }
+    const int nblk = N / 64, kb = item / nblk, nb = item % nblk, k0 = 64 * kb, n0 = 64 * nb;
+    const float* src = W + (size_t)(k0 + (lane >> 4)) * N + n0 + 4 * (lane & 15);
+    f32x4 v[16];
+#pragma unroll
+    for (int i = 0; i < 16; ++i) v[i] = *(const f32x4*)(src + (size_t)(4 * i) * N);
+    const int c = lane & 7;
+    f32x4 g0 = (f32x4){1.f, 1.f, 1.f, 1.f}, g1 = g0;
+    if (gk) { g0 = *(const f32x4*)(gk + k0 + 8 * c); g1 = *(const f32x4*)(gk + k0 + 8 * c + 4); }
+#pragma unroll
+    for (int i = 0; i < 16; ++i) { LAS float* d = scr + (4 * i + (lane >> 4)) * 65 + 4 * (lane & 15); d[0] = v[i].x; d[1] = v[i].y; d[2] = v[i].z; d[3] = v[i].w; }
     LDS_WAIT(); asm volatile("" ::: "memory");
-    const int c = lane & 7;
-#pragma unroll
-    for (int j = 0; j < 4; ++j) { const int n = (lane >> 3) + 8 * j; const LAS float* s = scr + (8 * c) * 33 + n;
-        v4u o; o.x = pk2(s[0 * 33], s[1 * 33]); o.y = pk2(s[2 * 33], s[3 * 33]); o.z = pk2(s[4 * 33], s[5 * 33]); o.w = pk2(s[6 * 33], s[7 * 33]);
+#pragma unroll
+    for (int j = 0; j < 8; ++j) { const int n = (lane >> 3) + 8 * j; const LAS float* sp = scr + (8 * c) * 65 + n;
+        v4u o; o.x = pk2(sp[0 * 65] * g0.x, sp[1 * 65] * g0.y); o.y = pk2(sp[2 * 65] * g0.z, sp[3 * 65] * g0.w); o.z = pk2(sp[4 * 65] * g1.x, sp[5 * 65] * g1.y); o.w = pk2(sp[6 * 65] * g1.z, sp[7 * 65] * g1.w);
         *(v4u*)(WT + (size_t)(n0 + n) * K + k0 + 8 * c) = o; }
     LDS_WAIT(); asm volatile("" ::: "memory");
 }
 
 __device__ __forceinline__ void p0_prologue(const Ctx& C, const Args& a) {
-    LAS float* scr = (LAS float*)(C.lds + C.wave * 16384);
+    LAS float* scr = (LAS float*)(C.lds + C.wave * 16640);
     const int gw = C.blk * NWAVES + C.wave, NGW = C.G * NWAVES;
-    constexpr int I_IN = (DM / 64) * (INW / 32), I_OUT = (DM / 64) * (DM / 32), I_F1 = (DM / 64) * (DFF / 32), I_F2 = (DFF / 64) * (DM / 32);
+    constexpr int I_IN = (DM / 64) * (INW / 64), I_OUT = (DM / 64) * (DM / 64), I_F1 = (DM / 64) * (DFF / 64), I_F2 = (DFF / 64) * (DM / 64);
     constexpr int PER_LAYER = I_IN + I_OUT + I_F1 + I_F2;
     for (int it = gw; it < DEPTH * PER_LAYER; it += NGW) {
         const int li = it / PER_LAYER; int r = it % PER_LAYER;
@@ -283,27 +290,33 @@
     for (int m = gw; m < M; m += NGW) {
         const f32x4* xr = (const f32x4*)(x + (size_t)m * DM) + C.lane; unsigned long long* o8 = (unsigned long long*)(xb + (size_t)m * DM) + C.lane; float s = 0.f;
 #pragma unroll
-        for (int j = 0; j < 8; ++j) { const f32x4 v = xr[64 * j]; s += (v.x * v.x + v.y * v.y) + (v.z * v.z + v.w * v.w);
-            o8[64 * j] = (unsigned long long)pk2(v.x, v.y) | ((unsigned long long)pk2(v.z, v.w) << 32); }
+        for (int j = 0; j < 8; ++j) { const f32x4 v = xr[64 * j]; const unsigned w0 = pk2(v.x, v.y), w1 = pk2(v.z, v.w);
+            const float r0 = bf_lo(w0), r1 = bf_hi(w0), r2 = bf_lo(w1), r3 = bf_hi(w1); s += (r0 * r0 + r1 * r1) + (r2 * r2 + r3 * r3);
+            o8[64 * j] = (unsigned long long)w0 | ((unsigned long long)w1 << 32); }
         s = wave_sum(s);
         if (C.lane == 0) rinv[m] = 1.f / sqrtf(s * (1.f / DM) + NORM_EPS);
     }
 }
 
-__device__ __forceinline__ void resid_phase(const Ctx& C, const Args& a, const float* xold, const float* y, const float* g) {
+__device__ __forceinline__ void resid_phase(const Ctx& C, const Args& a, const bf16* y, const float* g, bool last) {
     const int gw = C.blk * NWAVES + C.wave, NGW = C.G * NWAVES;
     const float* ssq = (const float*)(a.ws + WS_SSQ); bf16* xb = (bf16*)(a.ws + WS_XB); float* rinv = (float*)(a.ws + WS_RINV);
     for (int m = gw; m < M; m += NGW) {
         float p = (C.lane < 32) ? ssq[(size_t)m * 32 + C.lane] : 0.f; p = wave_sum(p);
         const float rs = 1.f / sqrtf(p * (1.f / DM) + NORM_EPS);
-        const f32x4* xr = (const f32x4*)(xold + (size_t)m * DM) + C.lane; const f32x4* yr = (const f32x4*)(y + (size_t)m * DM) + C.lane; const f32x4* gr = (const f32x4*)g + C.lane;
-        f32x4* orow = (f32x4*)(a.out + (size_t)m * DM) + C.lane; unsigned long long* o8 = (unsigned long long*)(xb + (size_t)m * DM) + C.lane; float s = 0.f;
-#pragma unroll
-        for (int j = 0; j < 8; ++j) { const f32x4 xv = xr[64 * j], yv = yr[64 * j], gv = gr[64 * j]; const f32x4 v = xv + yv * rs * gv;
-            s += (v.x * v.x + v.y * v.y) + (v.z * v.z + v.w * v.w); orow[64 * j] = v;
-            o8[64 * j] = (unsigned long long)pk2(v.x, v.y) | ((unsigned long long)pk2(v.z, v.w) << 32); }
+        uint2* xr = (uint2*)(xb + (size_t)m * DM) + C.lane; const uint2* yr = (const uint2*)(y + (size_t)m * DM) + C.lane; const f32x4* gr = (const f32x4*)g + C.lane;
+        f32x4* orow = (f32x4*)(a.out + (size_t)m * DM) + C.lane; float s = 0.f;
+        uint2 xv[8], yv[8];
+#pragma unroll
+        for (int j = 0; j < 8; ++j) { xv[j] = xr[64 * j]; yv[j] = yr[64 * j]; }
+#pragma unroll
+        for (int j = 0; j < 8; ++j) { const f32x4 gv = gr[64 * j]; const f32x4 yf = (f32x4){bf_lo(yv[j].x), bf_hi(yv[j].x), bf_lo(yv[j].y), bf_hi(yv[j].y)};
+            const f32x4 xf = (f32x4){bf_lo(xv[j].x), bf_hi(xv[j].x), bf_lo(xv[j].y), bf_hi(xv[j].y)}; const f32x4 v = xf + yf * rs * gv;
+            if (last) orow[64 * j] = v;
+            else { uint2 w; w.x = pk2(v.x, v.y); w.y = pk2(v.z, v.w); xr[64 * j] = w;
+                const float r0 = bf_lo(w.x), r1 = bf_hi(w.x), r2 = bf_lo(w.y), r3 = bf_hi(w.y); s += (r0 * r0 + r1 * r1) + (r2 * r2 + r3 * r3); } }
         s = wave_sum(s);
-        if (C.lane == 0) rinv[m] = 1.f / sqrtf(s * (1.f / DM) + NORM_EPS);
+        if (!last && C.lane == 0) rinv[m] = 1.f / sqrtf(s * (1.f / DM) + NORM_EPS);
     }
 }
 
@@ -342,7 +355,8 @@
 typedef short bf16x8_t __attribute__((ext_vector_type(8)));
 constexpr int D_KRS = 272, D_VRS = 320, D_KB = 64 * D_KRS, D_VB = 64 * D_VRS;
 constexpr int D_K0 = 0, D_K1 = D_KB, D_V0 = 2 * D_KB, D_V1 = 2 * D_KB + D_VB;
-__device__ __forceinline__ unsigned cvtpk(float lo, float hi) { unsigned r; asm volatile("v_cvt_pk_bf16_f32 %0, %1, %2" : "=v"(r) : "v"(lo), "v"(hi)); return r; }
+typedef float f32x2_t __attribute__((ext_vector_type(2))); typedef __bf16 bf16x2_t __attribute__((ext_vector_type(2)));
+__device__ __forceinline__ unsigned cvtpk(float lo, float hi) { const f32x2_t v = {lo, hi}; const bf16x2_t b = __builtin_convertvector(v, bf16x2_t); return __builtin_bit_cast(unsigned, b); }
 __device__ __forceinline__ v4i16_t tr_read(LAS unsigned char* p) { return __builtin_amdgcn_ds_read_tr16_b64_v4i16((LAS v4i16_t*)p); }
 
 __device__ __forceinline__ void diff_unit(const Ctx& C, const Args& a, int li, int bh, int qblk, float lam, float lam_init) {
@@ -385,6 +399,8 @@
 #pragma unroll
             for (int d0 = 0; d0 < 4; ++d0) { const bf16x8_t kf0 = *(LAS bf16x8_t*)(kb_ + d0 * 32), kf1 = *(LAS bf16x8_t*)(kb_ + 32 * D_KRS + d0 * 32);
                 p0 = __builtin_amdgcn_mfma_f32_32x32x16_bf16(kf0, qf[d0], p0, 0, 0, 0); p1 = __builtin_amdgcn_mfma_f32_32x32x16_bf16(kf1, qf[d0], p1, 0, 0, 0); }
+            v4i16_t tq0[3], tq1[3];
+            tq0[0] = tr_read(vb_); tq1[0] = tr_read(vb_ + 8 * D_VRS); tq0[1] = tr_read(vb_ + 64); tq1[1] = tr_read(vb_ + 64 + 8 * D_VRS);
             const float bb = slope2 * (float)(k0 + 4 * hi - qpos);
 #pragma unroll
             for (int r = 0; r < 16; ++r) { const int c = (r & 3) + 8 * (r >> 2); p0[r] = fmaf(p0[r], C2, bb + slope2 * (float)c); p1[r] = fmaf(p1[r], C2, bb + slope2 * (float)(c + 32)); }
@@ -411,13 +427,16 @@
               w.x = cvtpk(p0[8], p0[9]); w.y = cvtpk(p0[10], p0[11]); w.z = cvtpk(p0[12], p0[13]); w.w = cvtpk(p0[14], p0[15]); pb[1] = __builtin_bit_cast(bf16x8_t, w);
               w.x = cvtpk(p1[0], p1[1]); w.y = cvtpk(p1[2], p1[3]); w.z = cvtpk(p1[4], p1[5]); w.w = cvtpk(p1[6], p1[7]); pb[2] = __builtin_bit_cast(bf16x8_t, w);
               w.x = cvtpk(p1[8], p1[9]); w.y = cvtpk(p1[10], p1[11]); w.z = cvtpk(p1[12], p1[13]); w.w = cvtpk(p1[14], p1[15]); pb[3] = __builtin_bit_cast(bf16x8_t, w); }
-#pragma unroll
-            for (int ks = 0; ks < 4; ++ks)
-#pragma unroll
-                for (int i = 0; i < 4; ++i) { LAS unsigned char* vp = vb_ + (16 * ks) * D_VRS + i * 64;
-                    const v4i16_t t0 = tr_read(vp), t1 = tr_read(vp + 8 * D_VRS);
-                    const bf16x8_t vf = (bf16x8_t){t0[0], t0[1], t0[2], t0[3], t1[0], t1[1], t1[2], t1[3]};
-                    O[i] = __builtin_amdgcn_mfma_f32_32x32x16_bf16(vf, pb[ks], O[i], 0, 0, 0); }
+            __builtin_amdgcn_sched_barrier(0);
+#pragma unroll
+            for (int x = 0; x < 16; ++x) {
+                if (x + 2 < 16) { LAS unsigned char* vp = vb_ + (16 * ((x + 2) >> 2)) * D_VRS + ((x + 2) & 3) * 64; tq0[(x + 2) % 3] = tr_read(vp); tq1[(x + 2) % 3] = tr_read(vp + 8 * D_VRS); }
+                __builtin_amdgcn_sched_barrier(0);
+                { const v4i16_t t0 = tq0[x % 3], t1 = tq1[x % 3];
+                  const bf16x8_t vf = (bf16x8_t){t0[0], t0[1], t0[2], t0[3], t1[0], t1[1], t1[2], t1[3]};
+                  O[x & 3] = __builtin_amdgcn_mfma_f32_32x32x16_bf16(vf, pb[x >> 2], O[x & 3], 0, 0, 0); }
+                __builtin_amdgcn_sched_barrier(0);
+            }
         }
         if (t + 1 < NT) D_LSTORE(buf ^ 1);
         __syncthreads();
@@ -460,9 +479,9 @@
 
 constexpr int DL_VRS = 192, DL_VST = 32 * DL_VRS;
 constexpr size_t DP_O = 0, DP_M = 32 * MiB, DP_L = 33 * MiB;
-__device__ __forceinline__ void dil_tile(const Ctx& C, const bf16* kvb, int dil, int rc, int J0, float slope2, LAS unsigned char* vst, float& m, float& l, f32x16 (&O)[2]) {
+__device__ __forceinline__ void dil_tile(const Ctx& C, const bf16* kvb, int dil, int rc, int J, int c_lo, int c_hi, float slope2, LAS unsigned char* vst, float& m, float& l, f32x16 (&O)[2]) {
     const int lane = C.lane, r32 = lane & 31, hi = lane >> 5;
-    const int J = J0 + r32; const size_t t = (size_t)dil * J + rc;
+    const size_t t = (size_t)dil * J + rc;
     bf16x8_t qf[4];
 #pragma unroll
     for (int d0 = 0; d0 < 4; ++d0) qf[d0] = *(const bf16x8_t*)(kvb + t * INW + C_CQ + 16 * d0 + 8 * hi);
@@ -471,7 +490,6 @@
     for (int i = 0; i < 2; ++i)
 #pragma unroll
         for (int r = 0; r < 16; ++r) O[i][r] = 0.f;
-    const int c_hi = J0 >> 5; const int c_lo = (c_hi - 4 < 0) ? 0 : c_hi - 4;
     const float sd2 = slope2 * (float)dil, C2 = 0.125f * LOG2E;
     const int voff = (4 * hi + ((lane & 15) >> 2)) * DL_VRS + (16 * ((lane >> 4) & 1) + 4 * (lane & 3)) * 2;
     bf16x8_t kf[4]; v4u vr[4];
@@ -495,14 +513,8 @@
         const float bb = sd2 * (float)(jb - J);
 #pragma unroll
         for (int r = 0; r < 16; ++r) p[r] = fmaf(p[r], C2, bb + sd2 * (float)((r & 3) + 8 * (r >> 2)));
-        if (c == c_hi) {
-#pragma unroll
-            for (int r = 0; r < 16; ++r) if (jb + (r & 3) + 8 * (r >> 2) > J) p[r] = -INFINITY;
-        }
-        if (c == c_hi - 4) {
-#pragma unroll
-            for (int r = 0; r < 16; ++r) if (jb + (r & 3) + 8 * (r >> 2) < J - 128) p[r] = -INFINITY;
-        }
+#pragma unroll
+        for (int r = 0; r < 16; ++r) { const int jk = jb + (r & 3) + 8 * (r >> 2); if (jk > J || jk < J - 128) p[r] = -INFINITY; }
         float tmax = p[0];
 #pragma unroll
         for (int r = 1; r < 16; ++r) tmax = fmaxf(tmax, p[r]);
@@ -533,7 +545,7 @@
 #undef DL_LOADKV
     l += __shfl_xor(l, 32);
 }
-__device__ __forceinline__ void dil_unit(const Ctx& C, const Args& a, int b, int h, int seg) {
+__device__ __forceinline__ void dil_unit(const Ctx& C, const Args& a, int b, int h, int sg) {
     const bf16* proj = (const bf16*)(a.ws + WS_R + R_PROJ); bf16* mixed = (bf16*)(a.ws + WS_R + R_MIXED);
     unsigned char* part = a.ws + WS_R + R_Y1;
     float* PO = (float*)(part + DP_O); float* PM = (float*)(part + DP_M); float* PL = (float*)(part + DP_L);
@@ -545,9 +557,10 @@
     const size_t qbase = (size_t)(b * 8 + h) * SEQ;
     float m, l; f32x16 O[2];
 #pragma unroll 1
-    for (int i = 0; i < 4; ++i) { const int tl = C.wave * 4 + i, pat = tl >> 4, k = tl & 15;
-        const int dil = pat ? 4 : 1, rc = pat ? (k >> 2) : 0, J0 = pat ? (128 * seg + 32 * (k & 3)) : (512 * seg + 32 * k);
-        dil_tile(C, kvb, dil, rc, J0, slope2, vst, m, l, O);
+    for (int i = 0; i < 2; ++i) { const int tl = C.wave * 2 + i, pat = tl >> 3, k = tl & 7;
+        const int dil = pat ? 4 : 1, rc = pat ? (k >> 1) : 0, J0 = pat ? (64 * sg + 32 * (k & 1)) : (256 * sg + 32 * k);
+        const int c_hi = J0 >> 5, c_lo = (c_hi - 4 < 0) ? 0 : c_hi - 4;
+        dil_tile(C, kvb, dil, rc, J0 + r32, c_lo, c_hi, slope2, vst, m, l, O);
         const size_t idx = (size_t)pat * 65536 + qbase + (size_t)dil * (J0 + r32) + rc;
 #pragma unroll
         for (int ii = 0; ii < 2; ++ii)
@@ -556,21 +569,23 @@
         if (hi == 0) { PM[idx] = m; PL[idx] = l; } }
     __syncthreads();
 #pragma unroll 1
-    for (int i = 0; i < 2; ++i) { const int rc = C.wave * 2 + i, J0 = 32 * seg;
-        dil_tile(C, kvb, 16, rc, J0, slope2, vst, m, l, O);
-        const size_t t = (size_t)16 * (J0 + r32) + rc, i1 = qbase + t, i2 = 65536 + qbase + t;
+    for (int i = 0; i < 2; ++i) { const int rc = C.wave * 2 + i, J = 16 * sg + (r32 & 15);
+        dil_tile(C, kvb, 16, rc, J, 0, (16 * sg + 15) >> 5, slope2, vst, m, l, O);
+        const size_t t = (size_t)16 * J + rc, i1 = qbase + t, i2 = 65536 + qbase + t;
         const float m1 = PM[i1], l1 = PL[i1], m2 = PM[i2], l2 = PL[i2];
         const float mx = fmaxf(m, fmaxf(m1, m2));
         const float w3 = __builtin_amdgcn_exp2f(m - mx), w1 = __builtin_amdgcn_exp2f(m1 - mx), w2 = __builtin_amdgcn_exp2f(m2 - mx);
         const float inv = 1.f / (w3 * l + w1 * l1 + w2 * l2);
         bf16* orow = mixed + ((size_t)b * SEQ + t) * DM + 1024 + h * 64;
+        if (r32 < 16) {
 #pragma unroll
         for (int ii = 0; ii < 2; ++ii)
 #pragma unroll
             for (int g = 0; g < 4; ++g) { const int d = ii * 32 + 8 * g + 4 * hi; const f32x4 o1 = *(const f32x4*)(PO + i1 * 64 + d), o2 = *(const f32x4*)(PO + i2 * 64 + d);
                 const float v0 = (w3 * O[ii][4 * g] + w1 * o1.x + w2 * o2.x) * inv, v1 = (w3 * O[ii][4 * g + 1] + w1 * o1.y + w2 * o2.y) * inv;
                 const float v2 = (w3 * O[ii][4 * g + 2] + w1 * o1.z + w2 * o2.z) * inv, v3 = (w3 * O[ii][4 * g + 3] + w1 * o1.w + w2 * o2.w) * inv;
-                uint2 wv; wv.x = pk2(v0, v1); wv.y = pk2(v2, v3); *(uint2*)(orow + d) = wv; } }
+                uint2 wv; wv.x = pk2(v0, v1); wv.y = pk2(v2, v3); *(uint2*)(orow + d) = wv; }
+        } }
     __syncthreads();
 }
 
@@ -596,7 +611,7 @@
     const int g = C.wave;
     const float* W = a.in[4] + ((size_t)li * 8 + g) * 128 * 128; const float* bs = a.in[5] + ((size_t)li * 8 + g) * 128;
     const int aoff = (8 * hi + ((lane & 15) >> 2)) * G_VRS + (g * 64 + 16 * ((lane >> 4) & 1) + 4 * (lane & 3)) * 2;
-#pragma unroll 1
+#pragma unroll
     for (int tb = 0; tb < 4; ++tb) {
         f32x16 acc[2];
 #pragma unroll
@@ -605,9 +620,12 @@
             for (int r = 0; r < 16; ++r) acc[i][r] = 0.f;
         const int t = tb * 32 + r32;
         const float* wrow = W + t * 128 + 8 * hi;
-#pragma unroll 2
+        f32x4 wf[2 * (2 * 3 + 2)];
+#pragma unroll
+        for (int ks = 0; ks <= 2 * tb + 1; ++ks) { wf[2 * ks] = *(const f32x4*)(wrow + 16 * ks); wf[2 * ks + 1] = *(const f32x4*)(wrow + 16 * ks + 4); }
+#pragma unroll
         for (int ks = 0; ks <= 2 * tb + 1; ++ks) { const int s0 = 16 * ks, sb = s0 + 8 * hi;
-            const f32x4 w0 = *(const f32x4*)(wrow + s0), w1 = *(const f32x4*)(wrow + s0 + 4);
+            const f32x4 w0 = wf[2 * ks], w1 = wf[2 * ks + 1];
             float wv[8] = {w0.x, w0.y, w0.z, w0.w, w1.x, w1.y, w1.z, w1.w};
 #pragma unroll
             for (int j = 0; j < 8; ++j) if (sb + j > t) wv[j] = 0.f;
@@ -685,11 +703,11 @@
     unsigned* ctr = (unsigned*)a.ws + 64 * li + 32 * qsel;
     for (;;) {
         int it = next_item(C0, ctr);
-        if (it >= 64 + 256 + 128 + 256) break;
+        if (it >= 256 + 256 + 64 + 256) break;
         Ctx C = C0; { int t_ = C0.tid; asm volatile("" : "+v"(t_)); C.tid = t_; C.lane = t_ & 63; }
+        if (it < 256) { for (int rp_ = 0; rp_ < REP_DIL; ++rp_) { LAUNDER(Cr, C); dil_unit(Cr, a, it >> 6, (it >> 3) & 7, it & 7); } continue; } it -= 256;
+        if (it < 256) { for (int rp_ = 0; rp_ < REP_DIFF; ++rp_) { LAUNDER(Cr, C); diff_unit(Cr, a, li, it & 15, 15 - (it >> 4), lam, lam_init); } continue; } it -= 256;
         if (it < 64) { for (int rp_ = 0; rp_ < REP_GMLP; ++rp_) { LAUNDER(Cr, C); gmlp_unit(Cr, a, li, it); } continue; } it -= 64;
-        if (it < 256) { for (int rp_ = 0; rp_ < REP_DIFF; ++rp_) { LAUNDER(Cr, C); diff_unit(Cr, a, li, it & 15, 15 - (it >> 4), lam, lam_init); } continue; } it -= 256;
-        if (it < 128) { for (int rp_ = 0; rp_ < REP_DIL; ++rp_) { LAUNDER(Cr, C); dil_unit(Cr, a, it >> 5, (it >> 2) & 7, it & 3); } continue; } it -= 128;
         for (int rp_ = 0; rp_ < REP_CONV; ++rp_) { LAUNDER(Cr, C); conv_unit(Cr, a, li, it); }
     }
 }
@@ -769,7 +787,7 @@
     { volatile LAS unsigned* st_ = (volatile LAS unsigned*)((LAS unsigned char*)lds + LDS_BYTES - 32); if (threadIdx.x < 2) st_[threadIdx.x] = 0u; }
     __syncthreads();
     const XcdBarrier xbar = xcd_barrier_post((unsigned*)(ws + WS_BAR), (volatile LAS unsigned*)((LAS unsigned char*)lds + LDS_BYTES - 32));
-#define SEAM(k) do { if (IN(k) && IN((k) + 1)) { if ((k) == 0) cg::this_grid().sync(); else xcd_barrier(xbar); } } while (0)
+#define SEAM(k) do { if (IN(k) && IN((k) + 1)) { if (args.ph_hi > NPHASE) cg::this_grid().sync(); else xcd_barrier(xbar); } } while (0)
     if (IN(0)) { p0_prologue(C, args); }
     SEAM(0);
     for (int li = 0; li < DEPTH; ++li) {
@@ -792,11 +810,11 @@
         SEAM(p + 1);
         if (IN(p + 2)) {
             pg8::Gemm g{mixed, (const bf16*)(wb + W_OUT), M, DM, DM}; pg8::StaticOrder S; S.init(M, DM, Cl.G, Cl.blk);
-            pg8::EpiF32Ssq E{y1, DM, ssq};
-            for (int rep_ = 0; rep_ < GEMM_REPS; ++rep_) { int t2_ = Cl.tid; asm volatile("" : "+v"(t2_)); pg8::gemm_phase<pg8::EpiF32Ssq, pg8::StaticOrder, true, true>(Cl.lds, g, S, E, t2_); }
+            pg8::EpiBf16Ssq E{(bf16*)y1, DM, ssq};
+            for (int rep_ = 0; rep_ < GEMM_REPS; ++rep_) { int t2_ = Cl.tid; asm volatile("" : "+v"(t2_)); pg8::gemm_phase<pg8::EpiBf16Ssq, pg8::StaticOrder, true, true>(Cl.lds, g, S, E, t2_); }
         }
         SEAM(p + 2);
-        if (IN(p + 3)) { resid_phase(Cl, args, li == 0 ? args.in[0] : args.out, y1, args.in[2] + li * DM); }
+        if (IN(p + 3)) { resid_phase(Cl, args, (const bf16*)y1, args.in[2] + li * DM, false); }
         SEAM(p + 3);
         if (IN(p + 4)) {
             pg8::Gemm g{xb, (const bf16*)(wb + W_FF1), M, DFF, DM}; pg8::StaticOrder S; S.init(M, DFF, Cl.G, Cl.blk);
@@ -806,11 +824,11 @@
         SEAM(p + 4);
         if (IN(p + 5)) {
             pg8::Gemm g{fb, (const bf16*)(wb + W_FF2), M, DM, DFF}; pg8::StaticOrder S; S.init(M, DM, Cl.G, Cl.blk);
-            pg8::EpiF32Ssq E{y2, DM, ssq};
-            for (int rep_ = 0; rep_ < GEMM_REPS; ++rep_) { int t2_ = Cl.tid; asm volatile("" : "+v"(t2_)); pg8::gemm_phase<pg8::EpiF32Ssq, pg8::StaticOrder, true, true>(Cl.lds, g, S, E, t2_); }
+            pg8::EpiBf16Ssq E{(bf16*)y2, DM, ssq};
+            for (int rep_ = 0; rep_ < GEMM_REPS; ++rep_) { int t2_ = Cl.tid; asm volatile("" : "+v"(t2_)); pg8::gemm_phase<pg8::EpiBf16Ssq, pg8::StaticOrder, true, true>(Cl.lds, g, S, E, t2_); }
         }
         SEAM(p + 5);
-        if (IN(p + 6)) { resid_phase(Cl, args, args.out, y2, args.in[13] + li * DM); }
+        if (IN(p + 6)) { resid_phase(Cl, args, (const bf16*)y2, args.in[13] + li * DM, li == DEPTH - 1); }
         SEAM(p + 6);
     }
 #undef IN
```

New measurement: 1.772 ms. 1.16x faster.
